# Performance work log

Hardware: AMD Instinct MI355X
Metric: run time of the kernel (lower is better)

## Reference

```python
import jax, jax.numpy as jnp
from jax import lax

D_MODEL = 2048
BATCH = 2
SEQ = 4096
DEPTH = 1

MLA_HEADS = 8
MLA_Q_RANK = 512
MLA_KV_RANK = 512
MLA_NOPE = 128
MLA_ROPE = 64
MLA_V = 128
ROPE_THETA = 10000.0
FOX_HEADS = 8
FOX_HEAD_DIM = 128
MIX_WIDTH = MLA_HEADS * MLA_V + FOX_HEADS * FOX_HEAD_DIM
Q_BLOCK = 128
OFF_CQ = 0
OFF_CKV = OFF_CQ + MLA_Q_RANK
OFF_KR = OFF_CKV + MLA_KV_RANK
OFF_FQ = OFF_KR + MLA_ROPE
OFF_FK = OFF_FQ + FOX_HEADS * FOX_HEAD_DIM
OFF_FV = OFF_FK + FOX_HEADS * FOX_HEAD_DIM
OFF_FF = OFF_FV + FOX_HEADS * FOX_HEAD_DIM
IN_WIDTH = OFF_FF + FOX_HEADS
PEER_HEADS = 8
PEER_NKEYS = 128
PEER_EXPERTS = PEER_NKEYS * PEER_NKEYS
PEER_KEY_DIM = 128
PEER_TOPK = 16
PEER_TOKEN_BLOCK = 128
PLE_DIM = 256
ALPHA = (2 * DEPTH) ** 0.25
BETA = (8 * DEPTH) ** -0.25
NORM_EPS = 1e-6
NEG_INF = -1e30


def layer_norm(x, g, b):
    xf = x.astype(jnp.float32)
    mu = jnp.mean(xf, axis=-1, keepdims=True)
    var = jnp.mean(jnp.square(xf - mu), axis=-1, keepdims=True)
    y = (xf - mu) * lax.rsqrt(var + NORM_EPS)
    return (y * g.astype(jnp.float32) + b.astype(jnp.float32)).astype(x.dtype)


def rms_norm(x, g):
    xf = x.astype(jnp.float32)
    y = xf * lax.rsqrt(jnp.mean(jnp.square(xf), axis=-1, keepdims=True) + NORM_EPS)
    return (y * g.astype(jnp.float32)).astype(x.dtype)


def rope(x, cos, sin):
    half = x.shape[-1] // 2
    x1, x2 = x[..., :half], x[..., half:]
    cos = cos.astype(x.dtype)
    sin = sin.astype(x.dtype)
    return jnp.concatenate([x1 * cos - x2 * sin, x1 * sin + x2 * cos], axis=-1)


def to_blocks(t):
    b, s = t.shape[0], t.shape[1]
    return jnp.swapaxes(t.reshape((b, s // Q_BLOCK, Q_BLOCK) + t.shape[2:]), 0, 1)


def from_blocks(t):
    t = jnp.swapaxes(t, 0, 1)
    return t.reshape((t.shape[0], t.shape[1] * t.shape[2]) + t.shape[3:])


def causal_mask(start, seq):
    q_idx = start + jnp.arange(Q_BLOCK)
    k_idx = jnp.arange(seq)
    return k_idx[None, :] <= q_idx[:, None]


def mla_attention(q_nope, q_rope, k_nope, k_rope, v):
    seq = q_nope.shape[1]
    scale = (MLA_NOPE + MLA_ROPE) ** -0.5
    starts = jnp.arange(seq // Q_BLOCK) * Q_BLOCK

    def one_block(args):
        qn, qr, start = args
        s = (jnp.einsum('bqhd,bkhd->bhqk', qn, k_nope, preferred_element_type=jnp.float32)
             + jnp.einsum('bqhr,bkr->bhqk', qr, k_rope, preferred_element_type=jnp.float32)) * scale
        s = jnp.where(causal_mask(start, seq), s, NEG_INF)
        pr = jax.nn.softmax(s, axis=-1).astype(v.dtype)
        return jnp.einsum('bhqk,bkhd->bqhd', pr, v)

    out = lax.map(one_block, (to_blocks(q_nope), to_blocks(q_rope), starts))
    return from_blocks(out)


def fox_attention(q, k, v, cum_log_f):
    seq = q.shape[1]
    scale = FOX_HEAD_DIM ** -0.5
    starts = jnp.arange(seq // Q_BLOCK) * Q_BLOCK
    f_k = jnp.transpose(cum_log_f, (0, 2, 1))

    def one_block(args):
        qb, fq, start = args
        s = jnp.einsum('bqhd,bkhd->bhqk', qb, k, preferred_element_type=jnp.float32) * scale
        s = s + jnp.transpose(fq, (0, 2, 1))[..., :, None] - f_k[:, :, None, :]
        s = jnp.where(causal_mask(start, seq), s, NEG_INF)
        pr = jax.nn.softmax(s, axis=-1).astype(v.dtype)
        return jnp.einsum('bhqk,bkhd->bqhd', pr, v)

    out = lax.map(one_block, (to_blocks(q), to_blocks(cum_log_f), starts))
    return from_blocks(out)


def peer(h, w_q, keys1, keys2, u_tab, v_tab):
    b, s, d = h.shape
    half = PEER_KEY_DIM // 2
    q = (h @ w_q).reshape(b, s, PEER_HEADS, PEER_KEY_DIM)
    s1 = jnp.einsum('bshd,hnd->bshn', q[..., :half], keys1, preferred_element_type=jnp.float32)
    s2 = jnp.einsum('bshd,hnd->bshn', q[..., half:], keys2, preferred_element_type=jnp.float32)
    v1, i1 = lax.top_k(s1, PEER_TOPK)
    v2, i2 = lax.top_k(s2, PEER_TOPK)
    n_cand = PEER_TOPK * PEER_TOPK
    cand = (v1[..., :, None] + v2[..., None, :]).reshape(b, s, PEER_HEADS, n_cand)
    cidx = (i1[..., :, None] * PEER_NKEYS + i2[..., None, :]).reshape(b, s, PEER_HEADS, n_cand)
    sc, pos = lax.top_k(cand, PEER_TOPK)
    eidx = jnp.take_along_axis(cidx, pos, axis=-1)
    gate = jax.nn.softmax(sc, axis=-1).astype(h.dtype)

    t = PEER_TOKEN_BLOCK
    n = (b * s) // t
    hb = h.reshape(n, t, d)
    eb = eidx.reshape(n, t, PEER_HEADS, PEER_TOPK)
    gb = gate.reshape(n, t, PEER_HEADS, PEER_TOPK)

    def one_block(args):
        hx, e, g = args
        u = u_tab[e]
        a = jnp.einsum('thkd,td->thk', u, hx)
        act = jax.nn.gelu(a, approximate=False) * g
        return jnp.einsum('thk,thkd->td', act, v_tab[e])

    return lax.map(one_block, (hb, eb, gb)).reshape(b, s, d)


def setup_inputs(seed: int = 0) -> dict:
    key = jax.random.key(seed)
    ks = jax.random.split(key, 24)
    f32 = jnp.float32

    def nrm(k, shape, scale):
        return jax.random.normal(k, shape, f32) * scale

    L = DEPTH
    return {
        "x": nrm(ks[0], (BATCH, SEQ, D_MODEL), 1.0),
        "p": nrm(ks[1], (DEPTH, BATCH, SEQ, PLE_DIM), 1.0),
        "positions": jnp.broadcast_to(jnp.arange(SEQ, dtype=jnp.int32)[None, :], (BATCH, SEQ)),
        "w_in": nrm(ks[2], (L, D_MODEL, IN_WIDTH), D_MODEL ** -0.5),
        "b_forget": 1.0 + nrm(ks[3], (L, FOX_HEADS), 0.5),
        "g_q_norm": 1.0 + nrm(ks[4], (L, MLA_Q_RANK), 0.02),
        "w_uq": nrm(ks[5], (L, MLA_Q_RANK, MLA_HEADS * (MLA_NOPE + MLA_ROPE)), MLA_Q_RANK ** -0.5),
        "g_kv_norm": 1.0 + nrm(ks[6], (L, MLA_KV_RANK), 0.02),
        "w_ukv": nrm(ks[7], (L, MLA_KV_RANK, MLA_HEADS * (MLA_NOPE + MLA_V)), MLA_KV_RANK ** -0.5),
        "w_out": nrm(ks[8], (L, MIX_WIDTH, D_MODEL), BETA * MIX_WIDTH ** -0.5),
        "ln1_g": 1.0 + nrm(ks[9], (L, D_MODEL), 0.02),
        "ln1_b": nrm(ks[10], (L, D_MODEL), 0.02),
        "peer_wq": nrm(ks[11], (L, D_MODEL, PEER_HEADS * PEER_KEY_DIM), D_MODEL ** -0.5),
        "peer_keys1": nrm(ks[12], (L, PEER_HEADS, PEER_NKEYS, PEER_KEY_DIM // 2), (PEER_KEY_DIM // 2) ** -0.5),
        "peer_keys2": nrm(ks[13], (L, PEER_HEADS, PEER_NKEYS, PEER_KEY_DIM // 2), (PEER_KEY_DIM // 2) ** -0.5),
        "peer_u": nrm(ks[14], (L, PEER_EXPERTS, D_MODEL), D_MODEL ** -0.5),
        "peer_v": nrm(ks[15], (L, PEER_EXPERTS, D_MODEL), BETA * PEER_HEADS ** -0.5),
        "ple_wgate": nrm(ks[16], (L, D_MODEL, D_MODEL), D_MODEL ** -0.5),
        "ple_wproj": nrm(ks[17], (L, PLE_DIM, D_MODEL), BETA * PLE_DIM ** -0.5),
        "ln2_g": 1.0 + nrm(ks[18], (L, D_MODEL), 0.02),
        "ln2_b": nrm(ks[19], (L, D_MODEL), 0.02),
    }


def reference(x, p, positions, w_in, b_forget, g_q_norm, w_uq, g_kv_norm, w_ukv, w_out,
              ln1_g, ln1_b, peer_wq, peer_keys1, peer_keys2, peer_u, peer_v,
              ple_wgate, ple_wproj, ln2_g, ln2_b):
    b, s, _ = x.shape
    inv_freq = 1.0 / (ROPE_THETA ** (jnp.arange(0, MLA_ROPE, 2, dtype=jnp.float32) / MLA_ROPE))
    ang = positions.astype(jnp.float32)[..., None] * inv_freq
    cos, sin = jnp.cos(ang), jnp.sin(ang)

    h = x
    for i in range(DEPTH):
        z = h @ w_in[i]

        cq = rms_norm(z[..., OFF_CQ:OFF_CKV], g_q_norm[i])
        q = (cq @ w_uq[i]).reshape(b, s, MLA_HEADS, MLA_NOPE + MLA_ROPE)
        q_nope = q[..., :MLA_NOPE]
        q_rope = rope(q[..., MLA_NOPE:], cos[:, :, None, :], sin[:, :, None, :])
        ckv = rms_norm(z[..., OFF_CKV:OFF_KR], g_kv_norm[i])
        kv = (ckv @ w_ukv[i]).reshape(b, s, MLA_HEADS, MLA_NOPE + MLA_V)
        k_nope, v_mla = kv[..., :MLA_NOPE], kv[..., MLA_NOPE:]
        k_rope = rope(z[..., OFF_KR:OFF_FQ], cos, sin)
        o_mla = mla_attention(q_nope, q_rope, k_nope, k_rope, v_mla).reshape(b, s, MLA_HEADS * MLA_V)

        fq = z[..., OFF_FQ:OFF_FK].reshape(b, s, FOX_HEADS, FOX_HEAD_DIM)
        fk = z[..., OFF_FK:OFF_FV].reshape(b, s, FOX_HEADS, FOX_HEAD_DIM)
        fv = z[..., OFF_FV:OFF_FF].reshape(b, s, FOX_HEADS, FOX_HEAD_DIM)
        log_f = jax.nn.log_sigmoid(z[..., OFF_FF:IN_WIDTH].astype(jnp.float32) + b_forget[i].astype(jnp.float32))
        cum_log_f = lax.cumsum(log_f, axis=1)
        o_fox = fox_attention(fq, fk, fv, cum_log_f).reshape(b, s, FOX_HEADS * FOX_HEAD_DIM)

        mix = jnp.concatenate([o_mla, o_fox], axis=-1) @ w_out[i]
        h = layer_norm(ALPHA * h + mix, ln1_g[i], ln1_b[i])

        ffn = peer(h, peer_wq[i], peer_keys1[i], peer_keys2[i], peer_u[i], peer_v[i])
        ple = (p[i] @ ple_wproj[i]) * jax.nn.sigmoid(h @ ple_wgate[i])
        h = layer_norm(ALPHA * h + ffn + ple, ln2_g[i], ln2_b[i])
    return h
```

## Files before the change

kernel.hip:

```cpp
#include <hip/hip_runtime.h>
#include <hip/hip_bf16.h>
#include <hip/hip_cooperative_groups.h>
#include <stdint.h>
#include <cstdio>
namespace cg = cooperative_groups;

typedef unsigned short u16;
typedef short bf16x8 __attribute__((ext_vector_type(8)));
typedef float f32x4 __attribute__((ext_vector_type(4)));
typedef unsigned u32x4 __attribute__((ext_vector_type(4)));
typedef unsigned u32x2 __attribute__((ext_vector_type(2)));

#ifndef SINGLE_LAUNCH
#define SINGLE_LAUNCH 1
#endif

constexpr int T_ = 8192, D_ = 2048, S_ = 4096, NB_ = 2;
constexpr int INW = 4168;
constexpr int NPH = 8;
constexpr float ALPHA = 1.189207115002721f;
constexpr float EPS = 1e-6f;
constexpr int SMEM_BYTES = 65536 + 1024;

constexpr size_t al256(size_t x) { return (x + 255) & ~(size_t)255; }
constexpr size_t O_CTR = 0;
constexpr size_t O_WINT = O_CTR + 16384;
constexpr size_t O_WUQT = O_WINT + al256((size_t)4224 * 2048 * 2);
constexpr size_t O_WUKVT = O_WUQT + al256((size_t)1536 * 512 * 2);
constexpr size_t O_WOUTT = O_WUKVT + al256((size_t)2048 * 512 * 2);
constexpr size_t O_WPQT = O_WOUTT + al256((size_t)2048 * 2048 * 2);
constexpr size_t O_WGT = O_WPQT + al256((size_t)1024 * 2048 * 2);
constexpr size_t O_WPT = O_WGT + al256((size_t)2048 * 2048 * 2);
constexpr size_t O_PB = O_WPT + al256((size_t)2048 * 256 * 2);
constexpr size_t O_UB = O_PB + al256((size_t)8192 * 256 * 2);
constexpr size_t O_VB = O_UB + 2048;
constexpr size_t O_OMIX = O_UB + al256((size_t)16384 * 4096);
constexpr size_t O_CS = O_OMIX + al256((size_t)8192 * 2048 * 2);
constexpr size_t O_US = O_CS + al256((size_t)8192 * 32 * 8);
constexpr size_t O_VS = O_US + al256((size_t)16384 * 4);
constexpr size_t O_REGB = O_VS + al256((size_t)16384 * 4);
constexpr size_t O_XB = O_REGB;
constexpr size_t O_CQB = O_XB + al256((size_t)8192 * 2048 * 2);
constexpr size_t O_CKVB = O_CQB + al256((size_t)8192 * 512 * 2);
constexpr size_t O_QM = O_CKVB + al256((size_t)8192 * 512 * 2);
constexpr size_t O_KM = O_QM + al256((size_t)8192 * 8 * 192 * 2);
constexpr size_t O_VMT = O_KM + al256((size_t)8192 * 8 * 192 * 2);
constexpr size_t O_QF = O_VMT + al256((size_t)8192 * 8 * 128 * 2);
constexpr size_t O_KF = O_QF + al256((size_t)8192 * 8 * 128 * 2);
constexpr size_t O_VFT = O_KF + al256((size_t)8192 * 8 * 128 * 2);
constexpr size_t O_LOGF = O_VFT + al256((size_t)8192 * 8 * 128 * 2);
constexpr size_t O_FK = O_LOGF + al256((size_t)16 * 4096 * 4);
constexpr size_t O_ENDB = O_FK + al256((size_t)16 * 4096 * 4);
constexpr size_t O_Y1 = O_REGB;
constexpr size_t O_H1B = O_Y1 + al256((size_t)8192 * 2048 * 4);
constexpr size_t O_PQ = O_H1B + al256((size_t)8192 * 2048 * 2);
constexpr size_t O_GATE = O_PQ + al256((size_t)8192 * 128 * 4);
constexpr size_t O_ENDB2 = O_GATE + al256((size_t)8192 * 128 * 4);
static_assert(O_ENDB2 <= O_ENDB, "region B reuse overflow");
static_assert(O_ENDB <= (size_t)500 * 1024 * 1024, "workspace too large");

struct Params {
  const float *x, *p; const int* positions;
  const float *w_in, *b_forget, *g_q, *w_uq, *g_kv, *w_ukv, *w_out, *ln1_g, *ln1_b;
  const float *peer_wq, *keys1, *keys2, *peer_u, *peer_v, *wgate, *wproj, *ln2_g, *ln2_b;
  float* out;
  char* ws;
#define WSP(type, name, off) __device__ __forceinline__ type* name() const { return (type*)(ws + (off)); }
  WSP(unsigned, ctr, O_CTR) WSP(u16, WinT, O_WINT) WSP(u16, WuqT, O_WUQT) WSP(u16, WukvT, O_WUKVT) WSP(u16, WoutT, O_WOUTT)
  WSP(u16, WpqT, O_WPQT) WSP(u16, WgT, O_WGT) WSP(u16, WpT, O_WPT) WSP(u16, pb, O_PB) WSP(unsigned char, Uq, O_UB) WSP(unsigned char, Vq, O_VB) WSP(float, Us, O_US) WSP(float, Vs, O_VS)
  WSP(u16, omix, O_OMIX) WSP(float2, cs, O_CS)
  WSP(u16, xb, O_XB) WSP(u16, cqb, O_CQB) WSP(u16, ckvb, O_CKVB) WSP(u16, Qm, O_QM) WSP(u16, Km, O_KM) WSP(u16, VmT, O_VMT)
  WSP(u16, Qf, O_QF) WSP(u16, Kf, O_KF) WSP(u16, VfT, O_VFT) WSP(float, logf, O_LOGF) WSP(float, Fk, O_FK)
  WSP(float, y1, O_Y1) WSP(u16, h1b, O_H1B) WSP(int, eidxG, O_PQ) WSP(float, gateG, O_GATE)
#undef WSP
};

__device__ __forceinline__ int TID() { int t = threadIdx.x; asm volatile("" : "+v"(t)); return t; }
__device__ __forceinline__ unsigned pk2(float lo, float hi) {
  unsigned r; asm volatile("v_cvt_pk_bf16_f32 %0, %1, %2" : "=v"(r) : "v"(lo), "v"(hi)); return r;
}
__device__ __forceinline__ u16 f2bf(float f) { return (u16)(pk2(f, 0.f) & 0xffffu); }
__device__ __forceinline__ float bf2f(u16 v) { return __uint_as_float(((unsigned)v) << 16); }
__device__ __forceinline__ float bflo(unsigned v) { return __uint_as_float(v << 16); }
__device__ __forceinline__ float bfhi(unsigned v) { return __uint_as_float(v & 0xffff0000u); }

template <int CTRL> __device__ __forceinline__ int dppi(int v) { return __builtin_amdgcn_update_dpp(0, v, CTRL, 0xF, 0xF, false); }
template <int CTRL> __device__ __forceinline__ float dppf(float v) { return __int_as_float(dppi<CTRL>(__float_as_int(v))); }
__device__ __forceinline__ float rdlane(float v, int l) { return __int_as_float(__builtin_amdgcn_readlane(__float_as_int(v), l)); }

__device__ __forceinline__ float row_sum(float v) {
  v += dppf<0xB1>(v); v += dppf<0x4E>(v); v += dppf<0x141>(v); v += dppf<0x140>(v); return v;
}
__device__ __forceinline__ float row_max(float v) {
  v = fmaxf(v, dppf<0xB1>(v)); v = fmaxf(v, dppf<0x4E>(v)); v = fmaxf(v, dppf<0x141>(v)); v = fmaxf(v, dppf<0x140>(v)); return v;
}
__device__ __forceinline__ float wave_sum(float v) {
  v = row_sum(v);
  return (rdlane(v, 0) + rdlane(v, 16)) + (rdlane(v, 32) + rdlane(v, 48));
}
__device__ __forceinline__ float wave_max(float v) {
  v = row_max(v);
  return fmaxf(fmaxf(rdlane(v, 0), rdlane(v, 16)), fmaxf(rdlane(v, 32), rdlane(v, 48)));
}
__device__ __forceinline__ unsigned wave_umax(unsigned v) {
  unsigned t;
  t = (unsigned)dppi<0xB1>((int)v); v = v > t ? v : t;
  t = (unsigned)dppi<0x4E>((int)v); v = v > t ? v : t;
  t = (unsigned)dppi<0x141>((int)v); v = v > t ? v : t;
  t = (unsigned)dppi<0x140>((int)v); v = v > t ? v : t;
  unsigned a = (unsigned)__builtin_amdgcn_readlane((int)v, 0), b = (unsigned)__builtin_amdgcn_readlane((int)v, 16);
  unsigned c = (unsigned)__builtin_amdgcn_readlane((int)v, 32), d = (unsigned)__builtin_amdgcn_readlane((int)v, 48);
  a = a > b ? a : b; c = c > d ? c : d; return a > c ? a : c;
}
__device__ __forceinline__ unsigned ordkey(float f) {
  unsigned u = __float_as_uint(f);
  return (u & 0x80000000u) ? ~u : (u | 0x80000000u);
}

__device__ __forceinline__ void quant_chunk(const Params& p, int chunk) {
  const int tid = TID(), lane = tid & 63, wid = tid >> 6;
#pragma unroll 1
  for (int i16 = 0; i16 < 16; ++i16) {
    const int r = chunk * 64 + wid * 16 + i16;
    const int tab = r >> 14, row = r & 16383;
    const float* src = (tab ? p.peer_v : p.peer_u) + (size_t)row * D_;
    unsigned* dst = (unsigned*)((tab ? p.Vq() : p.Uq()) + (size_t)row * 4096);
    float4 v[8];
    float am = 0.f;
#pragma unroll
    for (int i = 0; i < 8; ++i) {
      v[i] = *(const float4*)(src + (i * 64 + lane) * 4);
      am = fmaxf(am, fmaxf(fmaxf(fabsf(v[i].x), fabsf(v[i].y)), fmaxf(fabsf(v[i].z), fabsf(v[i].w))));
    }
    am = wave_max(am);
    const float qs = am > 0.f ? 224.f / am : 1.f;
#pragma unroll
    for (int i = 0; i < 8; ++i) {
      unsigned w = __builtin_amdgcn_cvt_pk_fp8_f32(v[i].x * qs, v[i].y * qs, 0, false);
      w = __builtin_amdgcn_cvt_pk_fp8_f32(v[i].z * qs, v[i].w * qs, w, true);
      dst[i * 64 + lane] = w;
    }
    if (lane == 0) (tab ? p.Vs() : p.Us())[row] = am > 0.f ? am / 224.f : 1.f;
  }
}

__device__ void transpose_cvt(const float* __restrict__ W, int ldw, int K, int src_col0, int ncols,
                              u16* __restrict__ WT, int dst_row0, const float* __restrict__ kscale,
                              float* tile, int bid, int nb) {
  const int tiles_k = K / 64, tiles_n = ncols / 64, tid = TID();
#pragma unroll 1
  for (int t = bid; t < tiles_k * tiles_n; t += nb) {
    const int tk = t % tiles_k, tn = t / tiles_k, k0 = tk * 64, n0 = tn * 64;
#pragma unroll
    for (int i = 0; i < 4; ++i) {
      const int r = (tid >> 4) + 16 * i, c = (tid & 15) * 4;
      const float4 v = *(const float4*)(W + (size_t)(k0 + r) * ldw + src_col0 + n0 + c);
      const float sc = kscale ? kscale[k0 + r] : 1.f;
      tile[r * 65 + c + 0] = v.x * sc; tile[r * 65 + c + 1] = v.y * sc;
      tile[r * 65 + c + 2] = v.z * sc; tile[r * 65 + c + 3] = v.w * sc;
    }
    __syncthreads();
    {
      const int n = tid >> 2, kk = (tid & 3) * 16;
      unsigned w[8];
#pragma unroll
      for (int e = 0; e < 8; ++e) w[e] = pk2(tile[(kk + 2 * e) * 65 + n], tile[(kk + 2 * e + 1) * 65 + n]);
      u32x4* dst = (u32x4*)(WT + (size_t)(dst_row0 + n0 + n) * K + k0 + kk);
      dst[0] = u32x4{w[0], w[1], w[2], w[3]};
      dst[1] = u32x4{w[4], w[5], w[6], w[7]};
    }
    __syncthreads();
  }
}

__device__ void cvt_bf16(const float* __restrict__ src, u16* __restrict__ dst, size_t n8, size_t gtid, size_t gthreads) {
  for (size_t i = gtid; i < n8; i += gthreads) {
    const float4 a = ((const float4*)src)[2 * i], b = ((const float4*)src)[2 * i + 1];
    ((u32x4*)dst)[i] = u32x4{pk2(a.x, a.y), pk2(a.z, a.w), pk2(b.x, b.y), pk2(b.z, b.w)};
  }
}

__device__ void phase_prep(const Params& p, char* smem, int bid, int nb) {
  const int tid = TID(), lane = tid & 63, wid = tid >> 6;
  float* tile = (float*)smem;
  if (bid == 0 && tid == 0) p.ctr()[0] = 0;
  transpose_cvt(p.w_in, INW, D_, 0, 1024, p.WinT(), 0, nullptr, tile, bid, nb);
  transpose_cvt(p.w_in, INW, D_, 1088, 3072, p.WinT(), 1024, nullptr, tile, bid, nb);
  transpose_cvt(p.w_in, INW, D_, 1024, 64, p.WinT(), 4096, nullptr, tile, bid, nb);
  transpose_cvt(p.w_uq, 1536, 512, 0, 1536, p.WuqT(), 0, p.g_q, tile, bid, nb);
  transpose_cvt(p.w_ukv, 2048, 512, 0, 2048, p.WukvT(), 0, p.g_kv, tile, bid, nb);
  transpose_cvt(p.w_out, 2048, 2048, 0, 2048, p.WoutT(), 0, nullptr, tile, bid, nb);
  transpose_cvt(p.peer_wq, 1024, 2048, 0, 1024, p.WpqT(), 0, nullptr, tile, bid, nb);
  transpose_cvt(p.wgate, 2048, 2048, 0, 2048, p.WgT(), 0, nullptr, tile, bid, nb);
  transpose_cvt(p.wproj, 2048, 256, 0, 2048, p.WpT(), 0, nullptr, tile, bid, nb);
  const size_t gtid = (size_t)bid * 256 + tid, gth = (size_t)nb * 256;
  for (size_t i = gtid; i < (size_t)64 * 2048 / 8; i += gth) ((u32x4*)(p.WinT() + (size_t)4160 * 2048))[i] = u32x4{0, 0, 0, 0};
  cvt_bf16(p.p, p.pb(), (size_t)T_ * 256 / 8, gtid, gth);
  for (size_t i = gtid; i < (size_t)T_ * 32; i += gth) {
    const int t = (int)(i >> 5), fi = (int)(i & 31);
    const float invf = 1.0f / powf(10000.0f, (float)(2 * fi) / 64.0f);
    const float ang = (float)p.positions[t] * invf;
    const double rev = (double)ang * 0.15915494309189535;
    const float fr = (float)(rev - rint(rev));
    p.cs()[i] = make_float2(__builtin_amdgcn_cosf(fr), __builtin_amdgcn_sinf(fr));
  }
  __syncthreads();
  float* wff = (float*)smem;
  for (int i = tid; i < 2048 * 2; i += 256) {
    const int k = i >> 1, hf = i & 1;
    *(float4*)(wff + k * 8 + hf * 4) = *(const float4*)(p.w_in + (size_t)k * INW + 4160 + hf * 4);
  }
  __syncthreads();
  for (int t = bid * 4 + wid; t < T_; t += nb * 4) {
    float a[8];
#pragma unroll
    for (int e = 0; e < 8; ++e) a[e] = 0.f;
#pragma unroll 1
    for (int i = 0; i < 4; ++i) {
      const int k = (i * 64 + lane) * 8;
      const float4 x0 = *(const float4*)(p.x + (size_t)t * D_ + k), x1 = *(const float4*)(p.x + (size_t)t * D_ + k + 4);
      *(u32x4*)(p.xb() + (size_t)t * D_ + k) = u32x4{pk2(x0.x, x0.y), pk2(x0.z, x0.w), pk2(x1.x, x1.y), pk2(x1.z, x1.w)};
      const float xs[8] = {x0.x, x0.y, x0.z, x0.w, x1.x, x1.y, x1.z, x1.w};
#pragma unroll
      for (int j = 0; j < 8; ++j) {
        const float4 w0 = *(const float4*)(wff + (k + j) * 8), w1 = *(const float4*)(wff + (k + j) * 8 + 4);
        a[0] += xs[j] * w0.x; a[1] += xs[j] * w0.y; a[2] += xs[j] * w0.z; a[3] += xs[j] * w0.w;
        a[4] += xs[j] * w1.x; a[5] += xs[j] * w1.y; a[6] += xs[j] * w1.z; a[7] += xs[j] * w1.w;
      }
    }
    float mine = 0.f;
#pragma unroll
    for (int e = 0; e < 8; ++e) { const float s = wave_sum(a[e]); if (lane == e) mine = s; }
    if (lane < 8) {
      const float z = mine + p.b_forget[lane];
      const float ls = fminf(z, 0.f) - log1pf(expf(-fabsf(z)));
      const int b = t >> 12, s = t & 4095;
      p.logf()[((size_t)(b * 8 + lane)) * S_ + s] = ls;
    }
  }
}

__device__ __forceinline__ void gemm_core(const u16* __restrict__ A, int lda, const u16* __restrict__ Bt, int ldb,
                                          int K, int brow, int bcol, char* smem, f32x4 (&acc)[4][4]) {
  const int tid = TID(), wid = tid >> 6, lane = tid & 63, wr = wid >> 1, wc = wid & 1, fr = lane & 15, fq = lane >> 4;
#pragma unroll
  for (int m = 0; m < 4; ++m)
#pragma unroll
    for (int n = 0; n < 4; ++n) acc[m][n] = f32x4{0.f, 0.f, 0.f, 0.f};
  const int nk = K / 64;
  const int srow = tid >> 3, sch = (tid & 7) ^ ((tid >> 4) & 7);
  const u16* ga = A + (size_t)(brow + srow) * lda + sch * 8;
  const u16* gb = Bt + (size_t)(bcol + srow) * ldb + sch * 8;
  char* sdst = smem + tid * 16;
  auto issue = [&](int kt, int st) {
    char* sa = sdst + st * 32768;
#pragma unroll
    for (int i = 0; i < 4; ++i) {
      __builtin_amdgcn_global_load_lds((const unsigned*)(ga + (size_t)i * 32 * lda + kt * 64), (unsigned*)(sa + i * 4096), 16, 0, 0);
      __builtin_amdgcn_global_load_lds((const unsigned*)(gb + (size_t)i * 32 * ldb + kt * 64), (unsigned*)(sa + 16384 + i * 4096), 16, 0, 0);
    }
  };
  const int fx = (fr >> 1) & 7;
  const int a0 = (wr * 64 + fr) * 128 + ((fq ^ fx) * 16), a1 = (wr * 64 + fr) * 128 + (((4 + fq) ^ fx) * 16);
  const int b0 = 16384 + (wc * 64 + fr) * 128 + ((fq ^ fx) * 16), b1 = 16384 + (wc * 64 + fr) * 128 + (((4 + fq) ^ fx) * 16);
  asm volatile("s_waitcnt vmcnt(0)" ::: "memory");
  __syncthreads();
  issue(0, 0);
#pragma unroll 1
  for (int kt = 0; kt < nk; ++kt) {
    asm volatile("s_waitcnt vmcnt(0)" ::: "memory");
    __builtin_amdgcn_s_barrier();
    asm volatile("" ::: "memory");
    if (kt + 1 < nk) issue(kt + 1, (kt + 1) & 1);
    const char* sb = smem + (kt & 1) * 32768;
    bf16x8 At[4], Bl[4], At2[4], Bl2[4];
#pragma unroll
    for (int m = 0; m < 4; ++m) At[m] = *reinterpret_cast<const bf16x8*>(sb + a0 + m * 2048);
#pragma unroll
    for (int n = 0; n < 4; ++n) Bl[n] = *reinterpret_cast<const bf16x8*>(sb + b0 + n * 2048);
#pragma unroll
    for (int m = 0; m < 4; ++m) At2[m] = *reinterpret_cast<const bf16x8*>(sb + a1 + m * 2048);
#pragma unroll
    for (int n = 0; n < 4; ++n) Bl2[n] = *reinterpret_cast<const bf16x8*>(sb + b1 + n * 2048);
#pragma unroll
    for (int m = 0; m < 4; ++m)
#pragma unroll
      for (int n = 0; n < 4; ++n) acc[m][n] = __builtin_amdgcn_mfma_f32_16x16x32_bf16(At[m], Bl[n], acc[m][n], 0, 0, 0);
#pragma unroll
    for (int m = 0; m < 4; ++m)
#pragma unroll
      for (int n = 0; n < 4; ++n) acc[m][n] = __builtin_amdgcn_mfma_f32_16x16x32_bf16(At2[m], Bl2[n], acc[m][n], 0, 0, 0);
  }
}

template <class Epi>
__device__ __forceinline__ void gemm128(const u16* __restrict__ A, int lda, const u16* __restrict__ Bt, int ldb,
                                        int K, int brow, int bcol, char* smem, Epi epi) {
  const int tid = TID(), wid = tid >> 6, lane = tid & 63, wr = wid >> 1, wc = wid & 1, fr = lane & 15, fq = lane >> 4;
  f32x4 acc[4][4];
  gemm_core(A, lda, Bt, ldb, K, brow, bcol, smem, acc);
  epi(acc, brow + wr * 64, bcol + wc * 64, fr, fq);
}

__device__ __forceinline__ int vblock(int bid, int nb) { return (nb & 7) ? bid : (bid & 7) * (nb >> 3) + (bid >> 3); }
__device__ __forceinline__ void tile_rc(int t, int Nt, int& tm, int& tn) {
  const int g = t / (8 * Nt), q = t % (8 * Nt);
  tn = q >> 3; tm = g * 8 + (q & 7);
}

__device__ void phase_inproj(const Params& p, char* smem, int bid, int nb) {
  const int ntn = 33, ntiles = 64 * ntn;
  for (int t = vblock(bid, nb); t < ntiles; t += nb) {
    int tm, tn; tile_rc(t, ntn, tm, tn);
    gemm128(p.xb(), D_, p.WinT(), D_, D_, tm * 128, tn * 128, smem,
      [&](f32x4 (&acc)[4][4], int row0, int col0, int fr, int fq) {
        if (col0 < 1024) {
          u16* dst = col0 < 512 ? p.cqb() : p.ckvb(); const int cb = col0 & 511;
#pragma unroll
          for (int m = 0; m < 4; ++m)
#pragma unroll
            for (int n = 0; n < 4; ++n)
#pragma unroll
              for (int j = 0; j < 4; ++j) {
                const int row = row0 + m * 16 + fq * 4 + j;
                dst[(size_t)row * 512 + cb + n * 16 + fr] = f2bf(acc[m][n][j]);
              }
        } else if (col0 < 3072) {
          int c = col0 - 1024; u16* dst = c < 1024 ? p.Qf() : p.Kf(); c &= 1023;
          const int hh = c >> 7, d0 = c & 127;
#pragma unroll
          for (int m = 0; m < 4; ++m)
#pragma unroll
            for (int n = 0; n < 4; ++n)
#pragma unroll
              for (int j = 0; j < 4; ++j) {
                const int row = row0 + m * 16 + fq * 4 + j, b = row >> 12, s = row & 4095;
                dst[((size_t)(b * 8 + hh) * S_ + s) * 128 + d0 + n * 16 + fr] = f2bf(acc[m][n][j]);
              }
        } else if (col0 < 4096) {
          const int c = col0 - 3072, hh = c >> 7, d0 = c & 127;
#pragma unroll
          for (int m = 0; m < 4; ++m)
#pragma unroll
            for (int n = 0; n < 4; ++n) {
              const int row = row0 + m * 16 + fq * 4, b = row >> 12, s = row & 4095, dv = d0 + n * 16 + fr;
              *(u32x2*)(p.VfT() + ((size_t)(b * 8 + hh) * 128 + dv) * S_ + s) =
                  u32x2{pk2(acc[m][n][0], acc[m][n][1]), pk2(acc[m][n][2], acc[m][n][3])};
            }
        } else if (col0 == 4096) {
#pragma unroll
          for (int m = 0; m < 4; ++m)
#pragma unroll
            for (int j = 0; j < 4; ++j) {
              const int row = row0 + m * 16 + fq * 4 + j, b = row >> 12, s = row & 4095;
#pragma unroll
              for (int n = 0; n < 2; ++n) {
                const int i = n * 16 + fr;
                const float2 cs = p.cs()[(size_t)row * 32 + i];
                const float x1 = acc[m][n][j], x2 = acc[m][n + 2][j];
                const u16 o1 = f2bf(x1 * cs.x - x2 * cs.y), o2 = f2bf(x1 * cs.y + x2 * cs.x);
                for (int hh = 0; hh < 8; ++hh) {
                  u16* kd = p.Km() + ((size_t)(b * 8 + hh) * S_ + s) * 192 + 128;
                  kd[i] = o1; kd[32 + i] = o2;
                }
              }
            }
        }
      });
  }
}

__device__ __forceinline__ void compute_rs(const u16* __restrict__ src, int brow, float* rsv) {
  const int tid = TID(), row = tid >> 1, hf = tid & 1;
  const u16* r = src + (size_t)(brow + row) * 512 + hf * 256;
  float ss = 0.f;
#pragma unroll 4
  for (int i = 0; i < 32; ++i) {
    const u32x4 v = *(const u32x4*)(r + i * 8);
#pragma unroll
    for (int w = 0; w < 4; ++w) { const float a = bflo(v[w]), b = bfhi(v[w]); ss += a * a + b * b; }
  }
  ss += dppf<0xB1>(ss);
  if (hf == 0) rsv[row] = rsqrtf(ss * (1.f / 512.f) + EPS);
}

__device__ void phase_up(const Params& p, char* smem, int bid, int nb) {
  float* rsv = (float*)(smem + 65536);
  const int nq = 64 * 12, nkv = 64 * 16, njobs = nq + nkv + 16;
  for (int t = vblock(bid, nb); t < njobs; t += nb) {
    if (t < nq) {
      int tm, tn; tile_rc(t, 12, tm, tn);
      compute_rs(p.cqb(), tm * 128, rsv);
      gemm128(p.cqb(), 512, p.WuqT(), 512, 512, tm * 128, tn * 128, smem,
        [&](f32x4 (&acc)[4][4], int row0, int col0, int fr, int fq) {
          const int hh = col0 / 192, off = col0 % 192;
          const int lr0 = row0 & 127;
          if (off < 128) {
#pragma unroll
            for (int m = 0; m < 4; ++m)
#pragma unroll
              for (int j = 0; j < 4; ++j) {
                const int lr = lr0 + m * 16 + fq * 4 + j, row = (row0 - lr0) + lr, b = row >> 12, s = row & 4095;
                const float rs = rsv[lr];
                u16* qd = p.Qm() + ((size_t)(b * 8 + hh) * S_ + s) * 192 + off;
#pragma unroll
                for (int n = 0; n < 4; ++n) qd[n * 16 + fr] = f2bf(acc[m][n][j] * rs);
              }
          } else {
#pragma unroll
            for (int m = 0; m < 4; ++m)
#pragma unroll
              for (int j = 0; j < 4; ++j) {
                const int lr = lr0 + m * 16 + fq * 4 + j, row = (row0 - lr0) + lr, b = row >> 12, s = row & 4095;
                const float rs = rsv[lr];
                u16* qd = p.Qm() + ((size_t)(b * 8 + hh) * S_ + s) * 192 + 128;
#pragma unroll
                for (int n = 0; n < 2; ++n) {
                  const int i = n * 16 + fr;
                  const float2 cs = p.cs()[(size_t)row * 32 + i];
                  const float x1 = acc[m][n][j] * rs, x2 = acc[m][n + 2][j] * rs;
                  qd[i] = f2bf(x1 * cs.x - x2 * cs.y); qd[32 + i] = f2bf(x1 * cs.y + x2 * cs.x);
                }
              }
          }
        });
      __syncthreads();
    } else if (t < nq + nkv) {
      int tm, tn; tile_rc(t - nq, 16, tm, tn);
      compute_rs(p.ckvb(), tm * 128, rsv);
      gemm128(p.ckvb(), 512, p.WukvT(), 512, 512, tm * 128, tn * 128, smem,
        [&](f32x4 (&acc)[4][4], int row0, int col0, int fr, int fq) {
          const int hh = col0 >> 8, off = col0 & 255;
          const int lr0 = row0 & 127;
          if (off < 128) {
#pragma unroll
            for (int m = 0; m < 4; ++m)
#pragma unroll
              for (int j = 0; j < 4; ++j) {
                const int lr = lr0 + m * 16 + fq * 4 + j, row = (row0 - lr0) + lr, b = row >> 12, s = row & 4095;
                const float rs = rsv[lr];
                u16* kd = p.Km() + ((size_t)(b * 8 + hh) * S_ + s) * 192 + off;
#pragma unroll
                for (int n = 0; n < 4; ++n) kd[n * 16 + fr] = f2bf(acc[m][n][j] * rs);
              }
          } else {
#pragma unroll
            for (int m = 0; m < 4; ++m) {
              const int lr = lr0 + m * 16 + fq * 4, row = (row0 - lr0) + lr, b = row >> 12, s = row & 4095;
              const float r0 = rsv[lr], r1 = rsv[lr + 1], r2 = rsv[lr + 2], r3 = rsv[lr + 3];
#pragma unroll
              for (int n = 0; n < 4; ++n) {
                const int dv = off - 128 + n * 16 + fr;
                *(u32x2*)(p.VmT() + ((size_t)(b * 8 + hh) * 128 + dv) * S_ + s) =
                    u32x2{pk2(acc[m][n][0] * r0, acc[m][n][1] * r1), pk2(acc[m][n][2] * r2, acc[m][n][3] * r3)};
              }
            }
          }
        });
      __syncthreads();
    } else {
      const int seq = t - nq - nkv;
      if ((TID() >> 6) == 0) {
        const int lane = TID() & 63;
        const float* src = p.logf() + (size_t)seq * S_ + lane * 64;
        float* dst = p.Fk() + (size_t)seq * S_ + lane * 64;
        float sum = 0.f;
        for (int i = 0; i < 16; ++i) { const float4 v = *(const float4*)(src + i * 4); sum += v.x; sum += v.y; sum += v.z; sum += v.w; }
        float inc = sum;
#pragma unroll
        for (int d = 1; d < 64; d <<= 1) { const float o = __shfl_up(inc, d, 64); if (lane >= d) inc += o; }
        float run = inc - sum;
        for (int i = 0; i < 16; ++i) {
          const float4 v = *(const float4*)(src + i * 4); float4 o;
          run += v.x; o.x = run; run += v.y; o.y = run; run += v.z; o.z = run; run += v.w; o.w = run;
          *(float4*)(dst + i * 4) = o;
        }
      }
    }
  }
}

#ifdef ATTN_NAIVE
__device__ void phase_attn_naive(const Params& p, char* smem, int bid, int nb) {
  const int tid = TID(), lane = tid & 63, wid = tid >> 6;
  const int per = NB_ * 8 * S_, nrows = 2 * per;
  for (int r = bid * 4 + wid; r < nrows; r += nb * 4) {
    const int type = r / per, rr = r % per, bh = rr / S_, s = rr % S_;
    const int DQ = type ? 128 : 192;
    const u16* Q = type ? p.Qf() + ((size_t)bh * S_ + s) * 128 : p.Qm() + ((size_t)bh * S_ + s) * 192;
    const u16* Kb = type ? p.Kf() + (size_t)bh * S_ * 128 : p.Km() + (size_t)bh * S_ * 192;
    const u16* VT = (type ? p.VfT() : p.VmT()) + (size_t)bh * 128 * S_;
    const float* F = p.Fk() + (size_t)bh * S_;
    const float scale = type ? 0.08838834764831845f : 0.07216878364870322f;
    float m = -1e30f, l = 0.f;
    float acc[128];
#pragma unroll
    for (int d = 0; d < 128; ++d) acc[d] = 0.f;
    const float fqv = type ? F[s] : 0.f;
    for (int k0 = 0; k0 <= s; k0 += 64) {
      const int key = k0 + lane; const bool valid = key <= s; const int keyc = valid ? key : s;
      const u16* kr = Kb + (size_t)keyc * DQ;
      float sc = 0.f;
      for (int d = 0; d < DQ; d += 8) {
        const u32x4 kv = *(const u32x4*)(kr + d), qv = *(const u32x4*)(Q + d);
#pragma unroll
        for (int w = 0; w < 4; ++w) sc += bflo(kv[w]) * bflo(qv[w]) + bfhi(kv[w]) * bfhi(qv[w]);
      }
      sc *= scale;
      if (type) sc += fqv - F[keyc];
      if (!valid) sc = -1e30f;
      const float mx = wave_max(sc), mn = fmaxf(m, mx), alpha = __expf(m - mn);
      const float pr = valid ? __expf(sc - mn) : 0.f;
      m = mn; l = l * alpha + pr;
#pragma unroll
      for (int d = 0; d < 128; ++d) acc[d] = acc[d] * alpha + pr * bf2f(VT[(size_t)d * S_ + keyc]);
    }
    const float inv = 1.f / wave_sum(l);
    float o0 = 0.f, o1 = 0.f;
#pragma unroll
    for (int d = 0; d < 128; ++d) {
      const float o = wave_sum(acc[d]) * inv;
      if (lane == (d & 63)) { if (d < 64) o0 = o; else o1 = o; }
    }
    const int b = bh >> 3, hh = bh & 7;
    u16* od = p.omix() + ((size_t)(b * S_ + s)) * 2048 + type * 1024 + hh * 128;
    od[lane] = f2bf(o0); od[64 + lane] = f2bf(o1);
  }
}

#endif
typedef float f32x16 __attribute__((ext_vector_type(16)));
template <int TYPE>
__device__ __forceinline__ void attn_item(const Params& p, char* smem, int bh, int qb) {
  constexpr int DQK = TYPE ? 128 : 192, NKS = DQK / 16, KSTR = DQK * 2 + 16, VSTR = 128;
  constexpr int KCH = DQK / 8, NKL = 64 * KCH / 256;
  constexpr float C2 = (TYPE ? 0.08838834764831845f : 0.07216878364870322f) * 1.4426950408889634f;
  char* sK = smem; char* sV = smem + 25600; float* sF = (float*)(smem + 25600 + 32768);
  const int tid = TID(), lane = tid & 63, wid = tid >> 6, c = lane & 31, hi = lane >> 5;
  const u16* Qb = (TYPE ? p.Qf() : p.Qm()) + (size_t)bh * S_ * DQK;
  const u16* Kb = (TYPE ? p.Kf() : p.Km()) + (size_t)bh * S_ * DQK;
  const u16* Vb = (TYPE ? p.VfT() : p.VmT()) + (size_t)bh * 128 * S_;
  const float* Fb = p.Fk() + (size_t)bh * S_;
  const int qrow = qb * 128 + wid * 32;
  bf16x8 qf[NKS];
#pragma unroll
  for (int ks = 0; ks < NKS; ++ks) qf[ks] = *(const bf16x8*)(Qb + (size_t)(qrow + c) * DQK + ks * 16 + hi * 8);
  f32x16 o[4];
#pragma unroll
  for (int db = 0; db < 4; ++db)
#pragma unroll
    for (int r = 0; r < 16; ++r) o[db][r] = 0.f;
  float m = -1e30f, l = 0.f;
  const int ntiles = 2 * qb + 2;
  u32x4 kreg[NKL];
  float4 freg = make_float4(0.f, 0.f, 0.f, 0.f);
  const unsigned koff = (unsigned)tid * 16u;
  auto load_k = [&](int kt) {
    const char* kb = (const char*)(Kb + (size_t)kt * 64 * DQK);
#pragma unroll
    for (int i = 0; i < NKL; ++i) kreg[i] = *(const u32x4*)(kb + i * 4096 + koff);
    if (TYPE) { if (tid < 16) freg = *(const float4*)(Fb + kt * 64 + tid * 4); }
  };
  const unsigned voff = (unsigned)((((tid >> 3) * S_) + (((tid & 7) ^ ((tid >> 4) & 7)) * 8)) * 2);
  auto load_v = [&](int kt) {
    const char* vb = (const char*)(Vb + kt * 64);
    char* dst = sV + (kt & 1) * 16384 + tid * 16;
#pragma unroll
    for (int i = 0; i < 4; ++i)
      __builtin_amdgcn_global_load_lds((const unsigned*)(vb + (size_t)i * 32 * S_ * 2 + voff), (unsigned*)(dst + i * 4096), 16, 0, 0);
  };
  auto store_tile = [&]() {
#pragma unroll
    for (int i = 0; i < NKL; ++i) { const int ch = tid + 256 * i, key = ch / KCH, dc = ch % KCH; *(u32x4*)(sK + key * KSTR + dc * 16) = kreg[i]; }
    if (TYPE) { if (tid < 16) { const float L2E = 1.4426950408889634f; *(float4*)(sF + tid * 4) = make_float4(freg.x * L2E, freg.y * L2E, freg.z * L2E, freg.w * L2E); } }
  };
  const int krow = (c & 19) | ((c & 4) << 1) | ((c & 8) >> 1);
  const char* ka0 = sK + krow * KSTR + hi * 16;
  const char* ka1 = ka0 + 32 * KSTR;
  const int vx = (c >> 1) & 7;
  int vo[2][2];
#pragma unroll
  for (int kb = 0; kb < 2; ++kb)
#pragma unroll
    for (int s2 = 0; s2 < 2; ++s2) vo[kb][s2] = c * VSTR + (((4 * kb + 2 * s2 + hi) ^ vx) * 16);
  load_k(0); load_v(0);
#pragma unroll 1
  for (int kt = 0; kt < ntiles; ++kt) {
    asm volatile("s_waitcnt vmcnt(0)" ::: "memory");
    __syncthreads();
    store_tile();
    __syncthreads();
    if (kt + 1 < ntiles) { load_k(kt + 1); load_v(kt + 1); }
    const int k0 = kt * 64;
    const char* sVc = sV + (kt & 1) * 16384;
    if (k0 <= qrow + 31) {
      f32x16 p0, p1;
#pragma unroll
      for (int r = 0; r < 16; ++r) { p0[r] = 0.f; p1[r] = 0.f; }
#pragma unroll
      for (int ks = 0; ks < NKS; ++ks) {
        const bf16x8 a0 = *(const bf16x8*)(ka0 + ks * 32), a1 = *(const bf16x8*)(ka1 + ks * 32);
        p0 = __builtin_amdgcn_mfma_f32_32x32x16_bf16(a0, qf[ks], p0, 0, 0, 0);
        p1 = __builtin_amdgcn_mfma_f32_32x32x16_bf16(a1, qf[ks], p1, 0, 0, 0);
      }
      if (TYPE) {
#pragma unroll
        for (int s = 0; s < 2; ++s) {
          const float4 f0 = *(const float4*)(sF + 16 * s + 8 * hi), f1 = *(const float4*)(sF + 16 * s + 8 * hi + 4);
          const float4 g0 = *(const float4*)(sF + 32 + 16 * s + 8 * hi), g1 = *(const float4*)(sF + 32 + 16 * s + 8 * hi + 4);
          p0[8 * s + 0] = p0[8 * s + 0] * C2 - f0.x; p0[8 * s + 1] = p0[8 * s + 1] * C2 - f0.y; p0[8 * s + 2] = p0[8 * s + 2] * C2 - f0.z; p0[8 * s + 3] = p0[8 * s + 3] * C2 - f0.w;
          p0[8 * s + 4] = p0[8 * s + 4] * C2 - f1.x; p0[8 * s + 5] = p0[8 * s + 5] * C2 - f1.y; p0[8 * s + 6] = p0[8 * s + 6] * C2 - f1.z; p0[8 * s + 7] = p0[8 * s + 7] * C2 - f1.w;
          p1[8 * s + 0] = p1[8 * s + 0] * C2 - g0.x; p1[8 * s + 1] = p1[8 * s + 1] * C2 - g0.y; p1[8 * s + 2] = p1[8 * s + 2] * C2 - g0.z; p1[8 * s + 3] = p1[8 * s + 3] * C2 - g0.w;
          p1[8 * s + 4] = p1[8 * s + 4] * C2 - g1.x; p1[8 * s + 5] = p1[8 * s + 5] * C2 - g1.y; p1[8 * s + 6] = p1[8 * s + 6] * C2 - g1.z; p1[8 * s + 7] = p1[8 * s + 7] * C2 - g1.w;
        }
      } else {
#pragma unroll
        for (int r = 0; r < 16; ++r) { p0[r] *= C2; p1[r] *= C2; }
      }
      if (k0 + 63 > qrow) {
        const int lim = qrow + c - k0 - 8 * hi;
        const float NEG = -__builtin_inff();
#pragma unroll
        for (int r = 0; r < 16; ++r) {
          const int kb = 16 * (r >> 3) + (r & 7);
          if (kb > lim) p0[r] = NEG;
          if (kb + 32 > lim) p1[r] = NEG;
        }
      }
      float mx = p0[0];
#pragma unroll
      for (int r = 1; r < 16; ++r) mx = fmaxf(mx, p0[r]);
#pragma unroll
      for (int r = 0; r < 16; ++r) mx = fmaxf(mx, p1[r]);
      {
        auto rr = __builtin_amdgcn_permlane32_swap(__float_as_uint(mx), __float_as_uint(mx), false, false);
        mx = fmaxf(__uint_as_float(rr[0]), __uint_as_float(rr[1]));
      }
      const float mn = fmaxf(m, mx);
      const float alpha = __builtin_amdgcn_exp2f(m - mn);
      m = mn;
      if (!__all(alpha == 1.f)) {
#pragma unroll
        for (int db = 0; db < 4; ++db)
#pragma unroll
          for (int r = 0; r < 16; ++r) o[db][r] *= alpha;
      }
      float ps = 0.f;
#pragma unroll
      for (int r = 0; r < 16; ++r) { p0[r] = __builtin_amdgcn_exp2f(p0[r] - mn); p1[r] = __builtin_amdgcn_exp2f(p1[r] - mn); ps += p0[r] + p1[r]; }
      l = l * alpha + ps;
      bf16x8 pa[2][2];
#pragma unroll
      for (int s = 0; s < 2; ++s) {
        u32x4 w0 = {pk2(p0[8 * s + 0], p0[8 * s + 1]), pk2(p0[8 * s + 2], p0[8 * s + 3]), pk2(p0[8 * s + 4], p0[8 * s + 5]), pk2(p0[8 * s + 6], p0[8 * s + 7])};
        u32x4 w1 = {pk2(p1[8 * s + 0], p1[8 * s + 1]), pk2(p1[8 * s + 2], p1[8 * s + 3]), pk2(p1[8 * s + 4], p1[8 * s + 5]), pk2(p1[8 * s + 6], p1[8 * s + 7])};
        pa[0][s] = *reinterpret_cast<bf16x8*>(&w0); pa[1][s] = *reinterpret_cast<bf16x8*>(&w1);
      }
#pragma unroll
      for (int db = 0; db < 4; ++db)
#pragma unroll
        for (int kb = 0; kb < 2; ++kb)
#pragma unroll
          for (int s = 0; s < 2; ++s) {
            const bf16x8 av = *(const bf16x8*)(sVc + db * 32 * VSTR + vo[kb][s]);
            o[db] = __builtin_amdgcn_mfma_f32_32x32x16_bf16(av, pa[kb][s], o[db], 0, 0, 0);
          }
    }
  }
  {
    auto rr = __builtin_amdgcn_permlane32_swap(__float_as_uint(l), __float_as_uint(l), false, false);
    const float inv = 1.f / (__uint_as_float(rr[0]) + __uint_as_float(rr[1]));
    const int b = bh >> 3, hh = bh & 7;
    u16* od = p.omix() + ((size_t)(b * S_ + qrow + c)) * 2048 + TYPE * 1024 + hh * 128 + 4 * hi;
#pragma unroll
    for (int db = 0; db < 4; ++db)
#pragma unroll
      for (int g = 0; g < 4; ++g)
        *(u32x2*)(od + 32 * db + 8 * g) = u32x2{pk2(o[db][4 * g] * inv, o[db][4 * g + 1] * inv), pk2(o[db][4 * g + 2] * inv, o[db][4 * g + 3] * inv)};
  }
}

__device__ void phase_attn(const Params& p, char* smem, int bid, int nb) {
  int* sItem = (int*)(smem + 60000);
  const int x = bid & 7;
  unsigned* q = p.ctr() + 32 + x;
  for (;;) {
    __syncthreads();
    if (TID() == 0) *sItem = (int)atomicAdd(q, 1u);
    __syncthreads();
    const int item = *sItem;
    if (item >= 128) break;
    const int qb = 31 - (item >> 2), r = item & 3, type = r >> 1, bh = x + 8 * (r & 1);
    if (type == 0) attn_item<0>(p, smem, bh, qb); else attn_item<1>(p, smem, bh, qb);
  }
  unsigned* qc = p.ctr() + 48;
  for (;;) {
    __syncthreads();
    if (TID() == 0) *sItem = (int)atomicAdd(qc, 1u);
    __syncthreads();
    const int chunk = *sItem;
    if (chunk >= 512) break;
    quant_chunk(p, chunk);
  }
}

__device__ void phase_outproj(const Params& p, char* smem, int bid, int nb) {
  const int ntiles = 64 * 16;
  for (int t = vblock(bid, nb); t < ntiles; t += nb) {
    int tm, tn; tile_rc(t, 16, tm, tn);
    gemm128(p.omix(), D_, p.WoutT(), D_, D_, tm * 128, tn * 128, smem,
      [&](f32x4 (&acc)[4][4], int row0, int col0, int fr, int fq) {
#pragma unroll
        for (int m = 0; m < 4; ++m)
#pragma unroll
          for (int n = 0; n < 4; ++n)
#pragma unroll
            for (int j = 0; j < 4; ++j) {
              const size_t idx = (size_t)(row0 + m * 16 + fq * 4 + j) * D_ + col0 + n * 16 + fr;
              p.y1()[idx] = ALPHA * p.x[idx] + acc[m][n][j];
            }
      });
  }
}

__device__ void phase_ln1(const Params& p, int bid, int nb) {
  const int lane = TID() & 63, wid = TID() >> 6;
  for (int t = bid * 4 + wid; t < T_; t += nb * 4) {
    float* row = p.y1() + (size_t)t * D_;
    float4 v[8];
    float sum = 0.f;
#pragma unroll
    for (int i = 0; i < 8; ++i) { v[i] = *(const float4*)(row + (i * 64 + lane) * 4); sum += (v[i].x + v[i].y) + (v[i].z + v[i].w); }
    const float mu = wave_sum(sum) * (1.f / D_);
    float sq = 0.f;
#pragma unroll
    for (int i = 0; i < 8; ++i) {
      v[i].x -= mu; v[i].y -= mu; v[i].z -= mu; v[i].w -= mu;
      sq += (v[i].x * v[i].x + v[i].y * v[i].y) + (v[i].z * v[i].z + v[i].w * v[i].w);
    }
    const float rstd = rsqrtf(wave_sum(sq) * (1.f / D_) + EPS);
#pragma unroll
    for (int i = 0; i < 8; ++i) {
      const int c = (i * 64 + lane) * 4;
      const float4 g = *(const float4*)(p.ln1_g + c), bb = *(const float4*)(p.ln1_b + c);
      float4 o; o.x = v[i].x * rstd * g.x + bb.x; o.y = v[i].y * rstd * g.y + bb.y; o.z = v[i].z * rstd * g.z + bb.z; o.w = v[i].w * rstd * g.w + bb.w;
      *(float4*)(row + c) = o;
      *(u32x2*)(p.h1b() + (size_t)t * D_ + c) = u32x2{pk2(o.x, o.y), pk2(o.z, o.w)};
    }
  }
}

__device__ __forceinline__ void ins16(unsigned (&t)[16], unsigned x) {
#pragma unroll
  for (int i = 0; i < 16; ++i) { const unsigned hi = t[i] > x ? t[i] : x; x = t[i] > x ? x : t[i]; t[i] = hi; }
}
__device__ __forceinline__ void ins16p(unsigned (&ck)[16], int (&ce)[16], unsigned x, int xe) {
#pragma unroll
  for (int i = 0; i < 16; ++i) {
    const bool sw = x > ck[i];
    const unsigned nk = sw ? x : ck[i], nx = sw ? ck[i] : x;
    const int ne = sw ? xe : ce[i], nxe = sw ? ce[i] : xe;
    ck[i] = nk; x = nx; ce[i] = ne; xe = nxe;
  }
}
__device__ __forceinline__ float unordkey(unsigned k) { return __uint_as_float((k & 0x80000000u) ? (k & 0x7fffffffu) : ~k); }

__device__ __forceinline__ void route_tile(const Params& p, char* smem, f32x4 (&acc)[4][4], int tm, int h) {
  const int tid = TID(), wid = tid >> 6, lane = tid & 63, wr = wid >> 1, wc = wid & 1, fr = lane & 15, fq = lane >> 4;
  __syncthreads();
  float* Qw = (float*)smem + wid * (64 * 65);
#pragma unroll
  for (int m = 0; m < 4; ++m)
#pragma unroll
    for (int n = 0; n < 4; ++n)
#pragma unroll
      for (int j = 0; j < 4; ++j) Qw[(m * 16 + fq * 4 + j) * 65 + n * 16 + fr] = acc[m][n][j];
  asm volatile("s_waitcnt lgkmcnt(0)" ::: "memory");
  float q[64];
#pragma unroll
  for (int d = 0; d < 64; ++d) q[d] = Qw[lane * 65 + d];
  __syncthreads();
  {
    float* ks = (float*)smem;
#pragma unroll
    for (int i = 0; i < 16; ++i) {
      const int idx = (i * 256 + tid) * 4;
      const float* src = (idx < 8192 ? p.keys1 : p.keys2) + (size_t)h * 8192 + (idx & 8191);
      *(float4*)(ks + idx) = *(const float4*)src;
    }
  }
  __syncthreads();
  unsigned t[16];
#pragma unroll
  for (int i = 0; i < 16; ++i) t[i] = 0u;
  {
    const float* kb = (const float*)smem + wc * 8192;
#pragma unroll 1
    for (int n = 0; n < 128; ++n) {
      float d0 = 0.f, d1 = 0.f, d2 = 0.f, d3 = 0.f;
#pragma unroll
      for (int i = 0; i < 16; ++i) {
        const float4 kv = *(const float4*)(kb + n * 64 + i * 4);
        d0 += kv.x * q[4 * i]; d1 += kv.y * q[4 * i + 1]; d2 += kv.z * q[4 * i + 2]; d3 += kv.w * q[4 * i + 3];
      }
      const float sc = (d0 + d1) + (d2 + d3);
      ins16(t, (ordkey(sc) & ~127u) | (unsigned)(127 - n));
    }
  }
  __syncthreads();
  unsigned* L = (unsigned*)smem;
#pragma unroll
  for (int r = 0; r < 16; ++r) L[(wc * 16 + r) * 128 + wr * 64 + lane] = t[r];
  __syncthreads();
  if (wid < 2) {
    const int tok = wid * 64 + lane;
    unsigned ck[16]; int ce[16];
#pragma unroll
    for (int i = 0; i < 16; ++i) { ck[i] = 0u; ce[i] = 0; }
#pragma unroll 1
    for (int a = 0; a < 16; ++a) {
      const unsigned ka = L[a * 128 + tok];
      const int i1a = (127 - (int)(ka & 127u)) * 128; const float v1a = unordkey(ka & ~127u);
      const int nbm1 = (int)((0x1112347FULL >> (4 * a)) & 15ULL);
#pragma unroll 1
      for (int b = 0; b <= nbm1; ++b) {
        const unsigned kb = L[(16 + b) * 128 + tok];
        const int i2b = 127 - (int)(kb & 127u); const float v2b = unordkey(kb & ~127u);
        ins16p(ck, ce, ordkey(v1a + v2b), i1a + i2b);
      }
    }
    float ex[16], sum = 0.f;
    const float mx = unordkey(ck[0]);
#pragma unroll
    for (int r = 0; r < 16; ++r) { ex[r] = __expf(unordkey(ck[r]) - mx); sum += ex[r]; }
    const float inv = 1.f / sum;
    const size_t o = ((size_t)(tm * 128 + tok) * 8 + h) * 16;
    int* ed = p.eidxG() + o; float* gd = p.gateG() + o;
#pragma unroll
    for (int r = 0; r < 16; r += 4) {
      *(int4*)(ed + r) = make_int4(ce[r], ce[r + 1], ce[r + 2], ce[r + 3]);
      *(float4*)(gd + r) = make_float4(ex[r] * inv, ex[r + 1] * inv, ex[r + 2] * inv, ex[r + 3] * inv);
    }
  }
}

__device__ void phase_mid(const Params& p, char* smem, int bid, int nb) {
  const int ng = 64 * 16, nq = 64 * 8;
  for (int t = vblock(bid, nb); t < ng + nq; t += nb) {
    if (t < ng) {
      int tm, tn; tile_rc(t, 16, tm, tn);
      f32x4 pacc[4][4], acc[4][4];
      gemm_core(p.pb(), 256, p.WpT(), 256, 256, tm * 128, tn * 128, smem, pacc);
      gemm_core(p.h1b(), D_, p.WgT(), D_, D_, tm * 128, tn * 128, smem, acc);
      {
        const int tid = TID(), wid = tid >> 6, lane = tid & 63, wr = wid >> 1, wc = wid & 1, fr = lane & 15, fq = lane >> 4;
        const size_t base = (size_t)(tm * 128 + wr * 64 + fq * 4) * D_ + tn * 128 + wc * 64 + fr;
        const float* yb = p.y1() + base;
        float* ob = p.out + base;
#pragma unroll
        for (int m = 0; m < 4; ++m) {
#pragma unroll
          for (int n = 0; n < 4; ++n)
#pragma unroll
            for (int j = 0; j < 4; ++j) {
              const int o = (m * 16 + j) * D_ + n * 16;
              const float sg = 1.f / (1.f + __expf(-acc[m][n][j]));
              ob[o] = ALPHA * yb[o] + pacc[m][n][j] * sg;
            }
        }
      }
    } else {
      int tm, tn; tile_rc(t - ng, 8, tm, tn);
      f32x4 acc[4][4];
      gemm_core(p.h1b(), D_, p.WpqT(), D_, D_, tm * 128, tn * 128, smem, acc);
      route_tile(p, smem, acc, tm, tn);
    }
  }
}

__device__ __forceinline__ float gelu_exact(float a) {
  const float x = fabsf(a) * 0.7071067811865476f;
  const float t = __builtin_amdgcn_rcpf(1.f + 0.3275911f * x);
  const float poly = t * (0.254829592f + t * (-0.284496736f + t * (1.421413741f + t * (-1.453152027f + t * 1.061405429f))));
  const float er = 1.f - poly * __expf(-x * x);
  return 0.5f * a * (1.f + (a < 0.f ? -er : er));
}

template <int NPER, int IDXMASK>
__device__ __forceinline__ int top16(unsigned (&k)[NPER], int lane) {
  int mine = 0;
#pragma unroll 1
  for (int r = 0; r < 16; ++r) {
    unsigned loc = k[0];
#pragma unroll
    for (int i = 1; i < NPER; ++i) loc = loc > k[i] ? loc : k[i];
    const unsigned best = wave_umax(loc);
#pragma unroll
    for (int i = 0; i < NPER; ++i) if (k[i] == best) k[i] = 0u;
    if (lane == r) mine = IDXMASK - (int)(best & (unsigned)IDXMASK);
  }
  return mine;
}

__device__ void phase_peer(const Params& p, char* smem, int bid, int nb) {
  const int tid = TID(), lane = tid & 63, wid = tid >> 6;
  float* qs = (float*)smem;
  float* sc = (float*)(smem + 8192);
  int* eidx = (int*)(smem + 24576);
  float* gts = (float*)(smem + 32768);
  for (int it = bid; it < T_ / 16; it += nb) {
    const int t0 = it * 16;
#pragma unroll
    for (int i = 0; i < 2; ++i) {
      const int idx = (i * 256 + tid) * 4;
      *(int4*)(eidx + idx) = *(const int4*)(p.eidxG() + (size_t)t0 * 128 + idx);
      *(float4*)(gts + idx) = *(const float4*)(p.gateG() + (size_t)t0 * 128 + idx);
    }
    __syncthreads();
    for (int ti = 0; ti < 4; ++ti) {
      const int tok = wid * 4 + ti, t = t0 + tok;
      typedef float f32x2 __attribute__((ext_vector_type(2)));
      float hreg[32], o[32];
#pragma unroll
      for (int c = 0; c < 2; ++c)
#pragma unroll
        for (int q = 0; q < 2; ++q) {
          const u32x4 hv = *(const u32x4*)(p.h1b() + (size_t)t * D_ + (c * 64 + lane) * 16 + q * 8);
#pragma unroll
          for (int w = 0; w < 4; ++w) { hreg[c * 16 + q * 8 + 2 * w] = bflo(hv[w]); hreg[c * 16 + q * 8 + 2 * w + 1] = bfhi(hv[w]); }
        }
#pragma unroll
      for (int i = 0; i < 32; ++i) o[i] = 0.f;
      const float* Us = p.Us(); const float* Vs = p.Vs();
      const unsigned char* Uq = p.Uq() + lane * 16; const unsigned char* Vq = p.Vq() + lane * 16;
      const int* ep = eidx + tok * 128; const float* gp = gts + tok * 128;
      u32x4 urA[2][2], vrA[2][2], urB[2][2], vrB[2][2];
      float gA[2], suA[2], svA[2], gB[2], suB[2], svB[2];
#define PEER_LOAD(UR, VR, G, SU, SV, J0)                                                              \
      _Pragma("unroll") for (int jj = 0; jj < 2; ++jj) {                                                \
        const int e = __builtin_amdgcn_readfirstlane(ep[(J0) + jj]);                                    \
        G[jj] = gp[(J0) + jj]; SU[jj] = Us[e]; SV[jj] = Vs[e];                                          \
        const unsigned char* up = Uq + (size_t)e * 4096; const unsigned char* vp = up + 2048;           \
        UR[jj][0] = *(const u32x4*)(up); UR[jj][1] = *(const u32x4*)(up + 1024);                        \
        VR[jj][0] = *(const u32x4*)(vp); VR[jj][1] = *(const u32x4*)(vp + 1024);                        \
      }
#define PEER_COMPUTE(UR, VR, G, SU, SV)                                                                 \
      _Pragma("unroll") for (int jj = 0; jj < 2; ++jj) {                                                \
        float d0 = 0.f, d1 = 0.f;                                                                       \
        _Pragma("unroll") for (int c = 0; c < 2; ++c)                                                   \
          _Pragma("unroll") for (int w = 0; w < 4; ++w) {                                               \
            const f32x2 lo = __builtin_amdgcn_cvt_pk_f32_fp8(UR[jj][c][w], false), hi2 = __builtin_amdgcn_cvt_pk_f32_fp8(UR[jj][c][w], true); \
            d0 += lo[0] * hreg[c * 16 + 4 * w]; d1 += lo[1] * hreg[c * 16 + 4 * w + 1];                \
            d0 += hi2[0] * hreg[c * 16 + 4 * w + 2]; d1 += hi2[1] * hreg[c * 16 + 4 * w + 3];          \
          }                                                                                             \
        const float av = wave_sum(d0 + d1) * SU[jj];                                                    \
        const float act = gelu_exact(av) * G[jj] * SV[jj];                                              \
        _Pragma("unroll") for (int c = 0; c < 2; ++c)                                                   \
          _Pragma("unroll") for (int w = 0; w < 4; ++w) {                                               \
            const f32x2 lo = __builtin_amdgcn_cvt_pk_f32_fp8(VR[jj][c][w], false), hi2 = __builtin_amdgcn_cvt_pk_f32_fp8(VR[jj][c][w], true); \
            o[c * 16 + 4 * w] += act * lo[0]; o[c * 16 + 4 * w + 1] += act * lo[1];                    \
            o[c * 16 + 4 * w + 2] += act * hi2[0]; o[c * 16 + 4 * w + 3] += act * hi2[1];              \
          }                                                                                             \
      }
      PEER_LOAD(urA, vrA, gA, suA, svA, 0)
#pragma unroll 1
      for (int j0 = 0; j0 < 128; j0 += 4) {
        PEER_LOAD(urB, vrB, gB, suB, svB, j0 + 2)
        PEER_COMPUTE(urA, vrA, gA, suA, svA)
        if (j0 + 4 < 128) { PEER_LOAD(urA, vrA, gA, suA, svA, j0 + 4) }
        PEER_COMPUTE(urB, vrB, gB, suB, svB)
      }
#undef PEER_LOAD
#undef PEER_COMPUTE
      float* orow = p.out + (size_t)t * D_;
      float sum = 0.f;
#pragma unroll
      for (int c = 0; c < 2; ++c)
#pragma unroll
        for (int q = 0; q < 4; ++q) {
          const float4 r0 = *(const float4*)(orow + (c * 64 + lane) * 16 + q * 4);
          o[c * 16 + q * 4 + 0] += r0.x; o[c * 16 + q * 4 + 1] += r0.y; o[c * 16 + q * 4 + 2] += r0.z; o[c * 16 + q * 4 + 3] += r0.w;
        }
#pragma unroll
      for (int i = 0; i < 32; ++i) sum += o[i];
      const float mu = wave_sum(sum) * (1.f / D_);
      float sq = 0.f;
#pragma unroll
      for (int i = 0; i < 32; ++i) { o[i] -= mu; sq += o[i] * o[i]; }
      const float rstd = rsqrtf(wave_sum(sq) * (1.f / D_) + EPS);
#pragma unroll
      for (int c = 0; c < 2; ++c)
#pragma unroll
        for (int q = 0; q < 4; ++q) {
          const int col = (c * 64 + lane) * 16 + q * 4;
          const float4 g0 = *(const float4*)(p.ln2_g + col), b0 = *(const float4*)(p.ln2_b + col);
          float4 w0;
          w0.x = o[c * 16 + q * 4 + 0] * rstd * g0.x + b0.x; w0.y = o[c * 16 + q * 4 + 1] * rstd * g0.y + b0.y;
          w0.z = o[c * 16 + q * 4 + 2] * rstd * g0.z + b0.z; w0.w = o[c * 16 + q * 4 + 3] * rstd * g0.w + b0.w;
          *(float4*)(orow + col) = w0;
        }
    }
    __syncthreads();
  }
}

template <int PH>
__device__ __forceinline__ void run_phase(const Params& p, char* smem, int bid, int nb) {
  if constexpr (PH == 0) phase_prep(p, smem, bid, nb);
  if constexpr (PH == 1) phase_inproj(p, smem, bid, nb);
  if constexpr (PH == 2) phase_up(p, smem, bid, nb);
#ifdef ATTN_NAIVE
  if constexpr (PH == 3) phase_attn_naive(p, smem, bid, nb);
#else
  if constexpr (PH == 3) phase_attn(p, smem, bid, nb);
#endif
  if constexpr (PH == 4) phase_outproj(p, smem, bid, nb);
  if constexpr (PH == 5) phase_ln1(p, bid, nb);
  if constexpr (PH == 6) phase_mid(p, smem, bid, nb);
  if constexpr (PH == 7) phase_peer(p, smem, bid, nb);
}

template <int PH>
__global__ void __launch_bounds__(256, 2) phase_kernel(Params p) {
  __shared__ __attribute__((aligned(16))) char smem[SMEM_BYTES];
  run_phase<PH>(p, smem, blockIdx.x, gridDim.x);
}

#define BW_CENSUS(j) (256 + (j) * 32)
#define BW_XSUB(j) (256 + 512 + (j) * 32)
#define BW_XGEN(j) (256 + 1024 + (j) * 32)
#define BW_TOP (256 + 1536)
#define BW_TOPGEN (256 + 1568)
__device__ __forceinline__ unsigned bw_ld(unsigned* p) { return __hip_atomic_load(p, __ATOMIC_RELAXED, __HIP_MEMORY_SCOPE_AGENT); }
__device__ __forceinline__ unsigned bw_add(unsigned* p, unsigned v) { return __hip_atomic_fetch_add(p, v, __ATOMIC_RELAXED, __HIP_MEMORY_SCOPE_AGENT); }
__device__ __forceinline__ unsigned xcc_id() { return (unsigned)__builtin_amdgcn_s_getreg((3 << 11) | 20) & 0xFu; }

__device__ __forceinline__ void grid_barrier(unsigned* bar, unsigned* st  ) {
  asm volatile("s_waitcnt vmcnt(0)" ::: "memory");
  __syncthreads();
  if (threadIdx.x == 0) {
    __builtin_amdgcn_s_waitcnt(0);
    const unsigned x = xcc_id();
    unsigned nloc = st[0], nx = st[1];
    if (nloc == 0u) {
      const unsigned G = gridDim.x;
      for (;;) {
        unsigned sum = 0u, cnt = 0u, mine = 0u;
#pragma unroll
        for (unsigned j = 0; j < 16; ++j) { const unsigned c = bw_ld(&bar[BW_CENSUS(j)]); sum += c; cnt += (c > 0u) ? 1u : 0u; mine = (j == x) ? c : mine; }
        nloc = mine; nx = cnt;
        if (sum == G) break;
        __builtin_amdgcn_s_sleep(1);
      }
      st[0] = nloc; st[1] = nx;
    }
    const unsigned old = bw_add(&bar[BW_XSUB(x)], 1u);
    const unsigned gen = old / nloc;
    if (old + 1u == (gen + 1u) * nloc) {
      __builtin_amdgcn_fence(__ATOMIC_RELEASE, "agent");
      asm volatile("s_waitcnt vmcnt(0)" ::: "memory");
      const unsigned og = bw_add(&bar[BW_TOP], 1u);
      const unsigned tg = og / nx;
      if (og + 1u == (tg + 1u) * nx) bw_add(&bar[BW_TOPGEN], 1u);
      else while (bw_ld(&bar[BW_TOPGEN]) == tg) __builtin_amdgcn_s_sleep(1);
      __builtin_amdgcn_fence(__ATOMIC_ACQUIRE, "agent");
      bw_add(&bar[BW_XGEN(x)], 1u);
      asm volatile("s_waitcnt vmcnt(0)" ::: "memory");
    } else {
      while (bw_ld(&bar[BW_XGEN(x)]) == gen) __builtin_amdgcn_s_sleep(1);
      __builtin_amdgcn_fence(__ATOMIC_ACQUIRE, "agent");
      asm volatile("s_waitcnt vmcnt(0)" ::: "memory");
    }
  }
  __syncthreads();
}

#if SINGLE_LAUNCH
typedef const __attribute__((address_space(4))) unsigned long long* kargp_t;
static_assert(sizeof(Params) % 8 == 0, "Params must be a pack of 8-byte fields");
#define RUN_PHASE(N) run_phase<N>(p_, smem, bid, nb);
__global__ void __launch_bounds__(256, 2) fwd_kernel(Params p_) {
  __shared__ __attribute__((aligned(16))) char smem[SMEM_BYTES + 64];
  const int bid = blockIdx.x, nb = gridDim.x;
  unsigned* bar = (unsigned*)(p_.ws + O_CTR);
  unsigned* st = (unsigned*)(smem + SMEM_BYTES);
  if (threadIdx.x == 0) { st[0] = 0u; st[1] = 0u; (void)bw_add(&bar[BW_CENSUS(xcc_id())], 1u); }
  if (p_.out == nullptr) cg::this_grid().sync();
  RUN_PHASE(0) grid_barrier(bar, st);
  RUN_PHASE(1) grid_barrier(bar, st);
  RUN_PHASE(2) grid_barrier(bar, st);
  RUN_PHASE(3) grid_barrier(bar, st);
  RUN_PHASE(4) grid_barrier(bar, st);
  RUN_PHASE(5) grid_barrier(bar, st);
  RUN_PHASE(6) grid_barrier(bar, st);
  RUN_PHASE(7)
}
#endif

extern "C" void kernel_launch(void* const* d_in, const int* in_sizes, int n_in, void* d_out, int out_size,
                              void* d_ws, size_t ws_size, hipStream_t stream) {
  (void)in_sizes; (void)n_in; (void)out_size; (void)ws_size;
  Params p{};
  p.x = (const float*)d_in[0]; p.p = (const float*)d_in[1]; p.positions = (const int*)d_in[2];
  p.w_in = (const float*)d_in[3]; p.b_forget = (const float*)d_in[4]; p.g_q = (const float*)d_in[5];
  p.w_uq = (const float*)d_in[6]; p.g_kv = (const float*)d_in[7]; p.w_ukv = (const float*)d_in[8];
  p.w_out = (const float*)d_in[9]; p.ln1_g = (const float*)d_in[10]; p.ln1_b = (const float*)d_in[11];
  p.peer_wq = (const float*)d_in[12]; p.keys1 = (const float*)d_in[13]; p.keys2 = (const float*)d_in[14];
  p.peer_u = (const float*)d_in[15]; p.peer_v = (const float*)d_in[16]; p.wgate = (const float*)d_in[17];
  p.wproj = (const float*)d_in[18]; p.ln2_g = (const float*)d_in[19]; p.ln2_b = (const float*)d_in[20];
  p.out = (float*)d_out;
  p.ws = (char*)d_ws;

  static int grid_blocks = 0;
  if (!grid_blocks) {
    int dev = 0, cus = 0, per_cu = 0;
    (void)hipGetDevice(&dev);
    (void)hipDeviceGetAttribute(&cus, hipDeviceAttributeMultiprocessorCount, dev);
#if SINGLE_LAUNCH
    (void)hipOccupancyMaxActiveBlocksPerMultiprocessor(&per_cu, fwd_kernel, 256, 0);
#else
    per_cu = 2;
#endif
    if (per_cu > 2) per_cu = 2;
    if (per_cu < 1) per_cu = 1;
    grid_blocks = cus * per_cu;
  }
#if SINGLE_LAUNCH
  (void)hipMemsetAsync(d_ws, 0, 16384, stream);
  void* args[] = {&p};
  hipError_t e = hipLaunchCooperativeKernel((void*)fwd_kernel, dim3(grid_blocks), dim3(256), args, 0, stream);
  if (e != hipSuccess) fprintf(stderr, "cooperative launch failed: %s (grid %d)\n", hipGetErrorString(e), grid_blocks);
#else
  phase_kernel<0><<<grid_blocks, 256, 0, stream>>>(p);
  phase_kernel<1><<<grid_blocks, 256, 0, stream>>>(p);
  phase_kernel<2><<<grid_blocks, 256, 0, stream>>>(p);
  phase_kernel<3><<<grid_blocks, 256, 0, stream>>>(p);
  phase_kernel<4><<<grid_blocks, 256, 0, stream>>>(p);
  phase_kernel<5><<<grid_blocks, 256, 0, stream>>>(p);
  phase_kernel<6><<<grid_blocks, 256, 0, stream>>>(p);
  phase_kernel<7><<<grid_blocks, 256, 0, stream>>>(p);
#endif
}
```

Measured before the change: 1.736 ms.

## Move to 512-thread blocks with 256x256 GEMM tiles and split-K rope-key projection

Raises the block size from 256 to 512 threads (one block per CU) with 130KB of LDS, and rewrites the GEMM core to use 256x256 tiles over 8 waves. Every phase is adjusted to the new block size. The PLE projection GEMM moves from the mid phase into the up phase and is stored as bf16. The rope-key columns of the input projection are computed with split-K and atomicAdd into an fp32 buffer, then rotated and scattered. The larger tiles aim to raise data reuse and cut tile count, but they lower occupancy, add atomics, and risk imbalance across blocks.

```diff
diff --git a/kernel.hip b/kernel.hip
--- a/kernel.hip
+++ b/kernel.hip
@@ -20,12 +20,13 @@
 constexpr int NPH = 8;
 constexpr float ALPHA = 1.189207115002721f;
 constexpr float EPS = 1e-6f;
-constexpr int SMEM_BYTES = 65536 + 1024;
+constexpr int NT = 512;
+constexpr int SMEM_BYTES = 133120;
 
 constexpr size_t al256(size_t x) { return (x + 255) & ~(size_t)255; }
 constexpr size_t O_CTR = 0;
 constexpr size_t O_WINT = O_CTR + 16384;
-constexpr size_t O_WUQT = O_WINT + al256((size_t)4224 * 2048 * 2);
+constexpr size_t O_WUQT = O_WINT + al256((size_t)4352 * 2048 * 2);
 constexpr size_t O_WUKVT = O_WUQT + al256((size_t)1536 * 512 * 2);
 constexpr size_t O_WOUTT = O_WUKVT + al256((size_t)2048 * 512 * 2);
 constexpr size_t O_WPQT = O_WOUTT + al256((size_t)2048 * 2048 * 2);
@@ -36,7 +37,8 @@
 constexpr size_t O_VB = O_UB + 2048;
 constexpr size_t O_OMIX = O_UB + al256((size_t)16384 * 4096);
 constexpr size_t O_CS = O_OMIX + al256((size_t)8192 * 2048 * 2);
-constexpr size_t O_US = O_CS + al256((size_t)8192 * 32 * 8);
+constexpr size_t O_PROJB = O_CS + al256((size_t)8192 * 32 * 8);
+constexpr size_t O_US = O_PROJB + al256((size_t)8192 * 2048 * 2);
 constexpr size_t O_VS = O_US + al256((size_t)16384 * 4);
 constexpr size_t O_REGB = O_VS + al256((size_t)16384 * 4);
 constexpr size_t O_XB = O_REGB;
@@ -50,7 +52,8 @@
 constexpr size_t O_VFT = O_KF + al256((size_t)8192 * 8 * 128 * 2);
 constexpr size_t O_LOGF = O_VFT + al256((size_t)8192 * 8 * 128 * 2);
 constexpr size_t O_FK = O_LOGF + al256((size_t)16 * 4096 * 4);
-constexpr size_t O_ENDB = O_FK + al256((size_t)16 * 4096 * 4);
+constexpr size_t O_KRS = O_FK + al256((size_t)16 * 4096 * 4);
+constexpr size_t O_ENDB = O_KRS + al256((size_t)8192 * 64 * 4);
 constexpr size_t O_Y1 = O_REGB;
 constexpr size_t O_H1B = O_Y1 + al256((size_t)8192 * 2048 * 4);
 constexpr size_t O_PQ = O_H1B + al256((size_t)8192 * 2048 * 2);
@@ -68,9 +71,9 @@
 #define WSP(type, name, off) __device__ __forceinline__ type* name() const { return (type*)(ws + (off)); }
   WSP(unsigned, ctr, O_CTR) WSP(u16, WinT, O_WINT) WSP(u16, WuqT, O_WUQT) WSP(u16, WukvT, O_WUKVT) WSP(u16, WoutT, O_WOUTT)
   WSP(u16, WpqT, O_WPQT) WSP(u16, WgT, O_WGT) WSP(u16, WpT, O_WPT) WSP(u16, pb, O_PB) WSP(unsigned char, Uq, O_UB) WSP(unsigned char, Vq, O_VB) WSP(float, Us, O_US) WSP(float, Vs, O_VS)
-  WSP(u16, omix, O_OMIX) WSP(float2, cs, O_CS)
+  WSP(u16, omix, O_OMIX) WSP(float2, cs, O_CS) WSP(u16, projb, O_PROJB)
   WSP(u16, xb, O_XB) WSP(u16, cqb, O_CQB) WSP(u16, ckvb, O_CKVB) WSP(u16, Qm, O_QM) WSP(u16, Km, O_KM) WSP(u16, VmT, O_VMT)
-  WSP(u16, Qf, O_QF) WSP(u16, Kf, O_KF) WSP(u16, VfT, O_VFT) WSP(float, logf, O_LOGF) WSP(float, Fk, O_FK)
+  WSP(u16, Qf, O_QF) WSP(u16, Kf, O_KF) WSP(u16, VfT, O_VFT) WSP(float, logf, O_LOGF) WSP(float, Fk, O_FK) WSP(float, krsum, O_KRS)
   WSP(float, y1, O_Y1) WSP(u16, h1b, O_H1B) WSP(int, eidxG, O_PQ) WSP(float, gateG, O_GATE)
 #undef WSP
 };
@@ -120,8 +123,8 @@
 __device__ __forceinline__ void quant_chunk(const Params& p, int chunk) {
   const int tid = TID(), lane = tid & 63, wid = tid >> 6;
 #pragma unroll 1
-  for (int i16 = 0; i16 < 16; ++i16) {
-    const int r = chunk * 64 + wid * 16 + i16;
+  for (int i16 = 0; i16 < 8; ++i16) {
+    const int r = chunk * 64 + wid * 8 + i16;
     const int tab = r >> 14, row = r & 16383;
     const float* src = (tab ? p.peer_v : p.peer_u) + (size_t)row * D_;
     unsigned* dst = (unsigned*)((tab ? p.Vq() : p.Uq()) + (size_t)row * 4096);
@@ -152,8 +155,8 @@
   for (int t = bid; t < tiles_k * tiles_n; t += nb) {
     const int tk = t % tiles_k, tn = t / tiles_k, k0 = tk * 64, n0 = tn * 64;
 #pragma unroll
-    for (int i = 0; i < 4; ++i) {
-      const int r = (tid >> 4) + 16 * i, c = (tid & 15) * 4;
+    for (int i = 0; i < 2; ++i) {
+      const int r = (tid >> 4) + 32 * i, c = (tid & 15) * 4;
       const float4 v = *(const float4*)(W + (size_t)(k0 + r) * ldw + src_col0 + n0 + c);
       const float sc = kscale ? kscale[k0 + r] : 1.f;
       tile[r * 65 + c + 0] = v.x * sc; tile[r * 65 + c + 1] = v.y * sc;
@@ -161,13 +164,11 @@
     }
     __syncthreads();
     {
-      const int n = tid >> 2, kk = (tid & 3) * 16;
-      unsigned w[8];
-#pragma unroll
-      for (int e = 0; e < 8; ++e) w[e] = pk2(tile[(kk + 2 * e) * 65 + n], tile[(kk + 2 * e + 1) * 65 + n]);
-      u32x4* dst = (u32x4*)(WT + (size_t)(dst_row0 + n0 + n) * K + k0 + kk);
-      dst[0] = u32x4{w[0], w[1], w[2], w[3]};
-      dst[1] = u32x4{w[4], w[5], w[6], w[7]};
+      const int n = tid >> 3, kk = (tid & 7) * 8;
+      unsigned w[4];
+#pragma unroll
+      for (int e = 0; e < 4; ++e) w[e] = pk2(tile[(kk + 2 * e) * 65 + n], tile[(kk + 2 * e + 1) * 65 + n]);
+      *(u32x4*)(WT + (size_t)(dst_row0 + n0 + n) * K + k0 + kk) = u32x4{w[0], w[1], w[2], w[3]};
     }
     __syncthreads();
   }
@@ -193,9 +194,10 @@
   transpose_cvt(p.peer_wq, 1024, 2048, 0, 1024, p.WpqT(), 0, nullptr, tile, bid, nb);
   transpose_cvt(p.wgate, 2048, 2048, 0, 2048, p.WgT(), 0, nullptr, tile, bid, nb);
   transpose_cvt(p.wproj, 2048, 256, 0, 2048, p.WpT(), 0, nullptr, tile, bid, nb);
-  const size_t gtid = (size_t)bid * 256 + tid, gth = (size_t)nb * 256;
-  for (size_t i = gtid; i < (size_t)64 * 2048 / 8; i += gth) ((u32x4*)(p.WinT() + (size_t)4160 * 2048))[i] = u32x4{0, 0, 0, 0};
+  const size_t gtid = (size_t)bid * NT + tid, gth = (size_t)nb * NT;
+  for (size_t i = gtid; i < (size_t)192 * 2048 / 8; i += gth) ((u32x4*)(p.WinT() + (size_t)4160 * 2048))[i] = u32x4{0, 0, 0, 0};
   cvt_bf16(p.p, p.pb(), (size_t)T_ * 256 / 8, gtid, gth);
+  for (size_t i = gtid; i < (size_t)T_ * 64 / 4; i += gth) ((float4*)p.krsum())[i] = make_float4(0.f, 0.f, 0.f, 0.f);
   for (size_t i = gtid; i < (size_t)T_ * 32; i += gth) {
     const int t = (int)(i >> 5), fi = (int)(i & 31);
     const float invf = 1.0f / powf(10000.0f, (float)(2 * fi) / 64.0f);
@@ -206,12 +208,12 @@
   }
   __syncthreads();
   float* wff = (float*)smem;
-  for (int i = tid; i < 2048 * 2; i += 256) {
+  for (int i = tid; i < 2048 * 2; i += NT) {
     const int k = i >> 1, hf = i & 1;
     *(float4*)(wff + k * 8 + hf * 4) = *(const float4*)(p.w_in + (size_t)k * INW + 4160 + hf * 4);
   }
   __syncthreads();
-  for (int t = bid * 4 + wid; t < T_; t += nb * 4) {
+  for (int t = bid * 8 + wid; t < T_; t += nb * 8) {
     float a[8];
 #pragma unroll
     for (int e = 0; e < 8; ++e) a[e] = 0.f;
@@ -240,29 +242,35 @@
   }
 }
 
+template <int WM, int WN>
 __device__ __forceinline__ void gemm_core(const u16* __restrict__ A, int lda, const u16* __restrict__ Bt, int ldb,
-                                          int K, int brow, int bcol, char* smem, f32x4 (&acc)[4][4]) {
-  const int tid = TID(), wid = tid >> 6, lane = tid & 63, wr = wid >> 1, wc = wid & 1, fr = lane & 15, fq = lane >> 4;
-#pragma unroll
-  for (int m = 0; m < 4; ++m)
-#pragma unroll
-    for (int n = 0; n < 4; ++n) acc[m][n] = f32x4{0.f, 0.f, 0.f, 0.f};
+                                          int K, int brow, int bcol, char* smem, f32x4 (&acc)[4 / WM][4][4]) {
+  constexpr int MS = 4 / WM, BN = 64 * WN, NBL = BN / 64;
+  static_assert(WM * WN == 8, "8 waves");
+  const int tid = TID(), wid = tid >> 6, lane = tid & 63, wr = wid / WN, wc = wid % WN, fr = lane & 15, fq = lane >> 4;
+#pragma unroll
+  for (int h = 0; h < MS; ++h)
+#pragma unroll
+    for (int m = 0; m < 4; ++m)
+#pragma unroll
+      for (int n = 0; n < 4; ++n) acc[h][m][n] = f32x4{0.f, 0.f, 0.f, 0.f};
   const int nk = K / 64;
   const int srow = tid >> 3, sch = (tid & 7) ^ ((tid >> 4) & 7);
   const u16* ga = A + (size_t)(brow + srow) * lda + sch * 8;
   const u16* gb = Bt + (size_t)(bcol + srow) * ldb + sch * 8;
   char* sdst = smem + tid * 16;
   auto issue = [&](int kt, int st) {
-    char* sa = sdst + st * 32768;
-#pragma unroll
-    for (int i = 0; i < 4; ++i) {
-      __builtin_amdgcn_global_load_lds((const unsigned*)(ga + (size_t)i * 32 * lda + kt * 64), (unsigned*)(sa + i * 4096), 16, 0, 0);
-      __builtin_amdgcn_global_load_lds((const unsigned*)(gb + (size_t)i * 32 * ldb + kt * 64), (unsigned*)(sa + 16384 + i * 4096), 16, 0, 0);
-    }
+    char* sa = sdst + st * 65536;
+#pragma unroll
+    for (int i = 0; i < 4; ++i)
+      __builtin_amdgcn_global_load_lds((const unsigned*)(ga + (size_t)i * 64 * lda + kt * 64), (unsigned*)(sa + i * 8192), 16, 0, 0);
+#pragma unroll
+    for (int i = 0; i < NBL; ++i)
+      __builtin_amdgcn_global_load_lds((const unsigned*)(gb + (size_t)i * 64 * ldb + kt * 64), (unsigned*)(sa + 32768 + i * 8192), 16, 0, 0);
   };
   const int fx = (fr >> 1) & 7;
-  const int a0 = (wr * 64 + fr) * 128 + ((fq ^ fx) * 16), a1 = (wr * 64 + fr) * 128 + (((4 + fq) ^ fx) * 16);
-  const int b0 = 16384 + (wc * 64 + fr) * 128 + ((fq ^ fx) * 16), b1 = 16384 + (wc * 64 + fr) * 128 + (((4 + fq) ^ fx) * 16);
+  const int arow = (wr * (256 / WM) + fr) * 128, brw = 32768 + (wc * 64 + fr) * 128;
+  const int c0 = (fq ^ fx) * 16, c1 = ((4 + fq) ^ fx) * 16;
   asm volatile("s_waitcnt vmcnt(0)" ::: "memory");
   __syncthreads();
   issue(0, 0);
@@ -272,34 +280,36 @@
     __builtin_amdgcn_s_barrier();
     asm volatile("" ::: "memory");
     if (kt + 1 < nk) issue(kt + 1, (kt + 1) & 1);
-    const char* sb = smem + (kt & 1) * 32768;
-    bf16x8 At[4], Bl[4], At2[4], Bl2[4];
-#pragma unroll
-    for (int m = 0; m < 4; ++m) At[m] = *reinterpret_cast<const bf16x8*>(sb + a0 + m * 2048);
-#pragma unroll
-    for (int n = 0; n < 4; ++n) Bl[n] = *reinterpret_cast<const bf16x8*>(sb + b0 + n * 2048);
-#pragma unroll
-    for (int m = 0; m < 4; ++m) At2[m] = *reinterpret_cast<const bf16x8*>(sb + a1 + m * 2048);
-#pragma unroll
-    for (int n = 0; n < 4; ++n) Bl2[n] = *reinterpret_cast<const bf16x8*>(sb + b1 + n * 2048);
-#pragma unroll
-    for (int m = 0; m < 4; ++m)
-#pragma unroll
-      for (int n = 0; n < 4; ++n) acc[m][n] = __builtin_amdgcn_mfma_f32_16x16x32_bf16(At[m], Bl[n], acc[m][n], 0, 0, 0);
-#pragma unroll
-    for (int m = 0; m < 4; ++m)
-#pragma unroll
-      for (int n = 0; n < 4; ++n) acc[m][n] = __builtin_amdgcn_mfma_f32_16x16x32_bf16(At2[m], Bl2[n], acc[m][n], 0, 0, 0);
-  }
-}
-
-template <class Epi>
-__device__ __forceinline__ void gemm128(const u16* __restrict__ A, int lda, const u16* __restrict__ Bt, int ldb,
-                                        int K, int brow, int bcol, char* smem, Epi epi) {
-  const int tid = TID(), wid = tid >> 6, lane = tid & 63, wr = wid >> 1, wc = wid & 1, fr = lane & 15, fq = lane >> 4;
-  f32x4 acc[4][4];
-  gemm_core(A, lda, Bt, ldb, K, brow, bcol, smem, acc);
-  epi(acc, brow + wr * 64, bcol + wc * 64, fr, fq);
+    const char* sb = smem + (kt & 1) * 65536;
+#pragma unroll
+    for (int ks = 0; ks < 2; ++ks) {
+      const int co = ks ? c1 : c0;
+      bf16x8 Bl[4];
+#pragma unroll
+      for (int n = 0; n < 4; ++n) Bl[n] = *reinterpret_cast<const bf16x8*>(sb + brw + co + n * 2048);
+#pragma unroll
+      for (int h = 0; h < MS; ++h) {
+        bf16x8 At[4];
+#pragma unroll
+        for (int m = 0; m < 4; ++m) At[m] = *reinterpret_cast<const bf16x8*>(sb + arow + co + (h * 4 + m) * 2048);
+#pragma unroll
+        for (int m = 0; m < 4; ++m)
+#pragma unroll
+          for (int n = 0; n < 4; ++n) acc[h][m][n] = __builtin_amdgcn_mfma_f32_16x16x32_bf16(At[m], Bl[n], acc[h][m][n], 0, 0, 0);
+      }
+    }
+  }
+}
+
+template <int WM, int WN, class Epi>
+__device__ __forceinline__ void gemm_tile(const u16* __restrict__ A, int lda, const u16* __restrict__ Bt, int ldb,
+                                          int K, int brow, int bcol, char* smem, Epi epi) {
+  constexpr int MS = 4 / WM;
+  const int tid = TID(), wid = tid >> 6, lane = tid & 63, wr = wid / WN, wc = wid % WN, fr = lane & 15, fq = lane >> 4;
+  f32x4 acc[MS][4][4];
+  gemm_core<WM, WN>(A, lda, Bt, ldb, K, brow, bcol, smem, acc);
+#pragma unroll
+  for (int h = 0; h < MS; ++h) epi(acc[h], brow + wr * (256 / WM) + h * 64, bcol + wc * 64, fr, fq);
 }
 
 __device__ __forceinline__ int vblock(int bid, int nb) { return (nb & 7) ? bid : (bid & 7) * (nb >> 3) + (bid >> 3); }
@@ -309,10 +319,29 @@
 }
 
 __device__ void phase_inproj(const Params& p, char* smem, int bid, int nb) {
-  const int ntn = 33, ntiles = 64 * ntn;
-  for (int t = vblock(bid, nb); t < ntiles; t += nb) {
+  const int ntn = 16, ntiles = 32 * ntn;
+  for (int t = vblock(bid, nb); t < ntiles + 256; t += nb) {
+    if (t >= ntiles) {
+      const int idx = t - ntiles, tm = idx >> 3, ks = idx & 7;
+      f32x4 acc[2][4][4];
+      gemm_core<2, 4>(p.xb() + ks * 256, D_, p.WinT() + ks * 256, D_, 256, tm * 256, 4096, smem, acc);
+      const int tid = TID(), wid = tid >> 6, lane = tid & 63, wr = wid >> 2, wc = wid & 3, fr = lane & 15, fq = lane >> 4;
+      if (wc == 0) {
+#pragma unroll
+        for (int h = 0; h < 2; ++h) {
+          float* kd = p.krsum() + (size_t)(tm * 256 + wr * 128 + h * 64 + fq * 4) * 64 + fr;
+#pragma unroll
+          for (int m = 0; m < 4; ++m)
+#pragma unroll
+            for (int n = 0; n < 4; ++n)
+#pragma unroll
+              for (int j = 0; j < 4; ++j) atomicAdd(kd + (m * 16 + j) * 64 + n * 16, acc[h][m][n][j]);
+        }
+      }
+      continue;
+    }
     int tm, tn; tile_rc(t, ntn, tm, tn);
-    gemm128(p.xb(), D_, p.WinT(), D_, D_, tm * 128, tn * 128, smem,
+    gemm_tile<2, 4>(p.xb(), D_, p.WinT(), D_, D_, tm * 256, tn * 256, smem,
       [&](f32x4 (&acc)[4][4], int row0, int col0, int fr, int fq) {
         if (col0 < 1024) {
           u16* dst = col0 < 512 ? p.cqb() : p.ckvb(); const int cb = col0 & 511;
@@ -385,16 +414,16 @@
 }
 
 __device__ void phase_up(const Params& p, char* smem, int bid, int nb) {
-  float* rsv = (float*)(smem + 65536);
-  const int nq = 64 * 12, nkv = 64 * 16, njobs = nq + nkv + 16;
+  float* rsv = (float*)(smem + 131072);
+  const int nq = 32 * 6, nkv = 32 * 8, npj = 32 * 8, ngm = nq + nkv + npj, njobs = ngm + 16 + 32;
   for (int t = vblock(bid, nb); t < njobs; t += nb) {
     if (t < nq) {
-      int tm, tn; tile_rc(t, 12, tm, tn);
-      compute_rs(p.cqb(), tm * 128, rsv);
-      gemm128(p.cqb(), 512, p.WuqT(), 512, 512, tm * 128, tn * 128, smem,
+      int tm, tn; tile_rc(t, 6, tm, tn);
+      compute_rs(p.cqb(), tm * 256, rsv);
+      gemm_tile<2, 4>(p.cqb(), 512, p.WuqT(), 512, 512, tm * 256, tn * 256, smem,
         [&](f32x4 (&acc)[4][4], int row0, int col0, int fr, int fq) {
           const int hh = col0 / 192, off = col0 % 192;
-          const int lr0 = row0 & 127;
+          const int lr0 = row0 & 255;
           if (off < 128) {
 #pragma unroll
             for (int m = 0; m < 4; ++m)
@@ -426,12 +455,12 @@
         });
       __syncthreads();
     } else if (t < nq + nkv) {
-      int tm, tn; tile_rc(t - nq, 16, tm, tn);
-      compute_rs(p.ckvb(), tm * 128, rsv);
-      gemm128(p.ckvb(), 512, p.WukvT(), 512, 512, tm * 128, tn * 128, smem,
+      int tm, tn; tile_rc(t - nq, 8, tm, tn);
+      compute_rs(p.ckvb(), tm * 256, rsv);
+      gemm_tile<2, 4>(p.ckvb(), 512, p.WukvT(), 512, 512, tm * 256, tn * 256, smem,
         [&](f32x4 (&acc)[4][4], int row0, int col0, int fr, int fq) {
           const int hh = col0 >> 8, off = col0 & 255;
-          const int lr0 = row0 & 127;
+          const int lr0 = row0 & 255;
           if (off < 128) {
 #pragma unroll
             for (int m = 0; m < 4; ++m)
@@ -458,8 +487,34 @@
           }
         });
       __syncthreads();
+    } else if (t < ngm) {
+      int tm, tn; tile_rc(t - nq - nkv, 8, tm, tn);
+      gemm_tile<2, 4>(p.pb(), 256, p.WpT(), 256, 256, tm * 256, tn * 256, smem,
+        [&](f32x4 (&acc)[4][4], int row0, int col0, int fr, int fq) {
+#pragma unroll
+          for (int m = 0; m < 4; ++m)
+#pragma unroll
+            for (int n = 0; n < 4; ++n)
+#pragma unroll
+              for (int j = 0; j < 4; ++j)
+                p.projb()[(size_t)(row0 + m * 16 + fq * 4 + j) * D_ + col0 + n * 16 + fr] = f2bf(acc[m][n][j]);
+        });
+    } else if (t >= ngm + 16) {
+      const int r0 = (t - ngm - 16) * 256, tid = TID();
+#pragma unroll 1
+      for (int it = 0; it < 16; ++it) {
+        const int pr = it * NT + tid, row = r0 + (pr >> 5), i = pr & 31, b = row >> 12, s = row & 4095;
+        const float x1 = p.krsum()[(size_t)row * 64 + i], x2 = p.krsum()[(size_t)row * 64 + 32 + i];
+        const float2 cs = p.cs()[(size_t)row * 32 + i];
+        const u16 o1 = f2bf(x1 * cs.x - x2 * cs.y), o2 = f2bf(x1 * cs.y + x2 * cs.x);
+#pragma unroll
+        for (int hh = 0; hh < 8; ++hh) {
+          u16* kd = p.Km() + ((size_t)(b * 8 + hh) * S_ + s) * 192 + 128;
+          kd[i] = o1; kd[32 + i] = o2;
+        }
+      }
     } else {
-      const int seq = t - nq - nkv;
+      const int seq = t - ngm;
       if ((TID() >> 6) == 0) {
         const int lane = TID() & 63;
         const float* src = p.logf() + (size_t)seq * S_ + lane * 64;
@@ -533,7 +588,7 @@
 template <int TYPE>
 __device__ __forceinline__ void attn_item(const Params& p, char* smem, int bh, int qb) {
   constexpr int DQK = TYPE ? 128 : 192, NKS = DQK / 16, KSTR = DQK * 2 + 16, VSTR = 128;
-  constexpr int KCH = DQK / 8, NKL = 64 * KCH / 256;
+  constexpr int KCH = DQK / 8, NKL = 64 * KCH / NT;
   constexpr float C2 = (TYPE ? 0.08838834764831845f : 0.07216878364870322f) * 1.4426950408889634f;
   char* sK = smem; char* sV = smem + 25600; float* sF = (float*)(smem + 25600 + 32768);
   const int tid = TID(), lane = tid & 63, wid = tid >> 6, c = lane & 31, hi = lane >> 5;
@@ -541,7 +596,7 @@
   const u16* Kb = (TYPE ? p.Kf() : p.Km()) + (size_t)bh * S_ * DQK;
   const u16* Vb = (TYPE ? p.VfT() : p.VmT()) + (size_t)bh * 128 * S_;
   const float* Fb = p.Fk() + (size_t)bh * S_;
-  const int qrow = qb * 128 + wid * 32;
+  const int qrow = qb * 256 + wid * 32;
   bf16x8 qf[NKS];
 #pragma unroll
   for (int ks = 0; ks < NKS; ++ks) qf[ks] = *(const bf16x8*)(Qb + (size_t)(qrow + c) * DQK + ks * 16 + hi * 8);
@@ -551,14 +606,14 @@
 #pragma unroll
     for (int r = 0; r < 16; ++r) o[db][r] = 0.f;
   float m = -1e30f, l = 0.f;
-  const int ntiles = 2 * qb + 2;
+  const int ntiles = 4 * qb + 4;
   u32x4 kreg[NKL];
   float4 freg = make_float4(0.f, 0.f, 0.f, 0.f);
   const unsigned koff = (unsigned)tid * 16u;
   auto load_k = [&](int kt) {
     const char* kb = (const char*)(Kb + (size_t)kt * 64 * DQK);
 #pragma unroll
-    for (int i = 0; i < NKL; ++i) kreg[i] = *(const u32x4*)(kb + i * 4096 + koff);
+    for (int i = 0; i < NKL; ++i) kreg[i] = *(const u32x4*)(kb + i * 8192 + koff);
     if (TYPE) { if (tid < 16) freg = *(const float4*)(Fb + kt * 64 + tid * 4); }
   };
   const unsigned voff = (unsigned)((((tid >> 3) * S_) + (((tid & 7) ^ ((tid >> 4) & 7)) * 8)) * 2);
@@ -566,12 +621,12 @@
     const char* vb = (const char*)(Vb + kt * 64);
     char* dst = sV + (kt & 1) * 16384 + tid * 16;
 #pragma unroll
-    for (int i = 0; i < 4; ++i)
-      __builtin_amdgcn_global_load_lds((const unsigned*)(vb + (size_t)i * 32 * S_ * 2 + voff), (unsigned*)(dst + i * 4096), 16, 0, 0);
+    for (int i = 0; i < 2; ++i)
+      __builtin_amdgcn_global_load_lds((const unsigned*)(vb + (size_t)i * 64 * S_ * 2 + voff), (unsigned*)(dst + i * 8192), 16, 0, 0);
   };
   auto store_tile = [&]() {
 #pragma unroll
-    for (int i = 0; i < NKL; ++i) { const int ch = tid + 256 * i, key = ch / KCH, dc = ch % KCH; *(u32x4*)(sK + key * KSTR + dc * 16) = kreg[i]; }
+    for (int i = 0; i < NKL; ++i) { const int ch = tid + NT * i, key = ch / KCH, dc = ch % KCH; *(u32x4*)(sK + key * KSTR + dc * 16) = kreg[i]; }
     if (TYPE) { if (tid < 16) { const float L2E = 1.4426950408889634f; *(float4*)(sF + tid * 4) = make_float4(freg.x * L2E, freg.y * L2E, freg.z * L2E, freg.w * L2E); } }
   };
   const int krow = (c & 19) | ((c & 4) << 1) | ((c & 8) >> 1);
@@ -689,8 +744,8 @@
     if (TID() == 0) *sItem = (int)atomicAdd(q, 1u);
     __syncthreads();
     const int item = *sItem;
-    if (item >= 128) break;
-    const int qb = 31 - (item >> 2), r = item & 3, type = r >> 1, bh = x + 8 * (r & 1);
+    if (item >= 64) break;
+    const int qb = 15 - (item >> 2), r = item & 3, type = r >> 1, bh = x + 8 * (r & 1);
     if (type == 0) attn_item<0>(p, smem, bh, qb); else attn_item<1>(p, smem, bh, qb);
   }
   unsigned* qc = p.ctr() + 48;
@@ -705,10 +760,10 @@
 }
 
 __device__ void phase_outproj(const Params& p, char* smem, int bid, int nb) {
-  const int ntiles = 64 * 16;
+  const int ntiles = 32 * 8;
   for (int t = vblock(bid, nb); t < ntiles; t += nb) {
-    int tm, tn; tile_rc(t, 16, tm, tn);
-    gemm128(p.omix(), D_, p.WoutT(), D_, D_, tm * 128, tn * 128, smem,
+    int tm, tn; tile_rc(t, 8, tm, tn);
+    gemm_tile<2, 4>(p.omix(), D_, p.WoutT(), D_, D_, tm * 256, tn * 256, smem,
       [&](f32x4 (&acc)[4][4], int row0, int col0, int fr, int fq) {
 #pragma unroll
         for (int m = 0; m < 4; ++m)
@@ -725,7 +780,7 @@
 
 __device__ void phase_ln1(const Params& p, int bid, int nb) {
   const int lane = TID() & 63, wid = TID() >> 6;
-  for (int t = bid * 4 + wid; t < T_; t += nb * 4) {
+  for (int t = bid * 8 + wid; t < T_; t += nb * 8) {
     float* row = p.y1() + (size_t)t * D_;
     float4 v[8];
     float sum = 0.f;
@@ -783,8 +838,8 @@
   {
     float* ks = (float*)smem;
 #pragma unroll
-    for (int i = 0; i < 16; ++i) {
-      const int idx = (i * 256 + tid) * 4;
+    for (int i = 0; i < 8; ++i) {
+      const int idx = (i * NT + tid) * 4;
       const float* src = (idx < 8192 ? p.keys1 : p.keys2) + (size_t)h * 8192 + (idx & 8191);
       *(float4*)(ks + idx) = *(const float4*)src;
     }
@@ -810,21 +865,21 @@
   __syncthreads();
   unsigned* L = (unsigned*)smem;
 #pragma unroll
-  for (int r = 0; r < 16; ++r) L[(wc * 16 + r) * 128 + wr * 64 + lane] = t[r];
+  for (int r = 0; r < 16; ++r) L[(wc * 16 + r) * 256 + wr * 64 + lane] = t[r];
   __syncthreads();
-  if (wid < 2) {
+  if (wid < 4) {
     const int tok = wid * 64 + lane;
     unsigned ck[16]; int ce[16];
 #pragma unroll
     for (int i = 0; i < 16; ++i) { ck[i] = 0u; ce[i] = 0; }
 #pragma unroll 1
     for (int a = 0; a < 16; ++a) {
-      const unsigned ka = L[a * 128 + tok];
+      const unsigned ka = L[a * 256 + tok];
       const int i1a = (127 - (int)(ka & 127u)) * 128; const float v1a = unordkey(ka & ~127u);
       const int nbm1 = (int)((0x1112347FULL >> (4 * a)) & 15ULL);
 #pragma unroll 1
       for (int b = 0; b <= nbm1; ++b) {
-        const unsigned kb = L[(16 + b) * 128 + tok];
+        const unsigned kb = L[(16 + b) * 256 + tok];
         const int i2b = 127 - (int)(kb & 127u); const float v2b = unordkey(kb & ~127u);
         ins16p(ck, ce, ordkey(v1a + v2b), i1a + i2b);
       }
@@ -834,7 +889,7 @@
 #pragma unroll
     for (int r = 0; r < 16; ++r) { ex[r] = __expf(unordkey(ck[r]) - mx); sum += ex[r]; }
     const float inv = 1.f / sum;
-    const size_t o = ((size_t)(tm * 128 + tok) * 8 + h) * 16;
+    const size_t o = ((size_t)(tm * 256 + tok) * 8 + h) * 16;
     int* ed = p.eidxG() + o; float* gd = p.gateG() + o;
 #pragma unroll
     for (int r = 0; r < 16; r += 4) {
@@ -845,35 +900,32 @@
 }
 
 __device__ void phase_mid(const Params& p, char* smem, int bid, int nb) {
-  const int ng = 64 * 16, nq = 64 * 8;
+  const int ng = 32 * 8, nq = 32 * 8;
   for (int t = vblock(bid, nb); t < ng + nq; t += nb) {
     if (t < ng) {
-      int tm, tn; tile_rc(t, 16, tm, tn);
-      f32x4 pacc[4][4], acc[4][4];
-      gemm_core(p.pb(), 256, p.WpT(), 256, 256, tm * 128, tn * 128, smem, pacc);
-      gemm_core(p.h1b(), D_, p.WgT(), D_, D_, tm * 128, tn * 128, smem, acc);
-      {
-        const int tid = TID(), wid = tid >> 6, lane = tid & 63, wr = wid >> 1, wc = wid & 1, fr = lane & 15, fq = lane >> 4;
-        const size_t base = (size_t)(tm * 128 + wr * 64 + fq * 4) * D_ + tn * 128 + wc * 64 + fr;
-        const float* yb = p.y1() + base;
-        float* ob = p.out + base;
-#pragma unroll
-        for (int m = 0; m < 4; ++m) {
-#pragma unroll
-          for (int n = 0; n < 4; ++n)
-#pragma unroll
-            for (int j = 0; j < 4; ++j) {
-              const int o = (m * 16 + j) * D_ + n * 16;
-              const float sg = 1.f / (1.f + __expf(-acc[m][n][j]));
-              ob[o] = ALPHA * yb[o] + pacc[m][n][j] * sg;
-            }
-        }
-      }
+      int tm, tn; tile_rc(t, 8, tm, tn);
+      gemm_tile<2, 4>(p.h1b(), D_, p.WgT(), D_, D_, tm * 256, tn * 256, smem,
+        [&](f32x4 (&acc)[4][4], int row0, int col0, int fr, int fq) {
+          const size_t base = (size_t)(row0 + fq * 4) * D_ + col0 + fr;
+          const float* yb = p.y1() + base;
+          const u16* pj = p.projb() + base;
+          float* ob = p.out + base;
+#pragma unroll
+          for (int m = 0; m < 4; ++m)
+#pragma unroll
+            for (int n = 0; n < 4; ++n)
+#pragma unroll
+              for (int j = 0; j < 4; ++j) {
+                const int o = (m * 16 + j) * D_ + n * 16;
+                const float sg = 1.f / (1.f + __expf(-acc[m][n][j]));
+                ob[o] = ALPHA * yb[o] + bf2f(pj[o]) * sg;
+              }
+        });
     } else {
       int tm, tn; tile_rc(t - ng, 8, tm, tn);
-      f32x4 acc[4][4];
-      gemm_core(p.h1b(), D_, p.WpqT(), D_, D_, tm * 128, tn * 128, smem, acc);
-      route_tile(p, smem, acc, tm, tn);
+      f32x4 acc[1][4][4];
+      gemm_core<4, 2>(p.h1b(), D_, p.WpqT(), D_, D_, tm * 256, tn * 128, smem, acc);
+      route_tile(p, smem, acc[0], tm, tn);
     }
   }
 }
@@ -907,12 +959,12 @@
   float* qs = (float*)smem;
   float* sc = (float*)(smem + 8192);
   int* eidx = (int*)(smem + 24576);
-  float* gts = (float*)(smem + 32768);
-  for (int it = bid; it < T_ / 16; it += nb) {
-    const int t0 = it * 16;
+  float* gts = (float*)(smem + 40960);
+  for (int it = bid; it < T_ / 32; it += nb) {
+    const int t0 = it * 32;
 #pragma unroll
     for (int i = 0; i < 2; ++i) {
-      const int idx = (i * 256 + tid) * 4;
+      const int idx = (i * NT + tid) * 4;
       *(int4*)(eidx + idx) = *(const int4*)(p.eidxG() + (size_t)t0 * 128 + idx);
       *(float4*)(gts + idx) = *(const float4*)(p.gateG() + (size_t)t0 * 128 + idx);
     }
@@ -1021,7 +1073,7 @@
 }
 
 template <int PH>
-__global__ void __launch_bounds__(256, 2) phase_kernel(Params p) {
+__global__ void __launch_bounds__(NT, 2) phase_kernel(Params p) {
   __shared__ __attribute__((aligned(16))) char smem[SMEM_BYTES];
   run_phase<PH>(p, smem, blockIdx.x, gridDim.x);
 }
@@ -1079,7 +1131,7 @@
 typedef const __attribute__((address_space(4))) unsigned long long* kargp_t;
 static_assert(sizeof(Params) % 8 == 0, "Params must be a pack of 8-byte fields");
 #define RUN_PHASE(N) run_phase<N>(p_, smem, bid, nb);
-__global__ void __launch_bounds__(256, 2) fwd_kernel(Params p_) {
+__global__ void __launch_bounds__(NT, 2) fwd_kernel(Params p_) {
   __shared__ __attribute__((aligned(16))) char smem[SMEM_BYTES + 64];
   const int bid = blockIdx.x, nb = gridDim.x;
   unsigned* bar = (unsigned*)(p_.ws + O_CTR);
@@ -1117,27 +1169,27 @@
     (void)hipGetDevice(&dev);
     (void)hipDeviceGetAttribute(&cus, hipDeviceAttributeMultiprocessorCount, dev);
 #if SINGLE_LAUNCH
-    (void)hipOccupancyMaxActiveBlocksPerMultiprocessor(&per_cu, fwd_kernel, 256, 0);
+    (void)hipOccupancyMaxActiveBlocksPerMultiprocessor(&per_cu, fwd_kernel, NT, 0);
 #else
     per_cu = 2;
 #endif
-    if (per_cu > 2) per_cu = 2;
+    if (per_cu > 1) per_cu = 1;
     if (per_cu < 1) per_cu = 1;
     grid_blocks = cus * per_cu;
   }
 #if SINGLE_LAUNCH
   (void)hipMemsetAsync(d_ws, 0, 16384, stream);
   void* args[] = {&p};
-  hipError_t e = hipLaunchCooperativeKernel((void*)fwd_kernel, dim3(grid_blocks), dim3(256), args, 0, stream);
+  hipError_t e = hipLaunchCooperativeKernel((void*)fwd_kernel, dim3(grid_blocks), dim3(NT), args, 0, stream);
   if (e != hipSuccess) fprintf(stderr, "cooperative launch failed: %s (grid %d)\n", hipGetErrorString(e), grid_blocks);
 #else
-  phase_kernel<0><<<grid_blocks, 256, 0, stream>>>(p);
-  phase_kernel<1><<<grid_blocks, 256, 0, stream>>>(p);
-  phase_kernel<2><<<grid_blocks, 256, 0, stream>>>(p);
-  phase_kernel<3><<<grid_blocks, 256, 0, stream>>>(p);
-  phase_kernel<4><<<grid_blocks, 256, 0, stream>>>(p);
-  phase_kernel<5><<<grid_blocks, 256, 0, stream>>>(p);
-  phase_kernel<6><<<grid_blocks, 256, 0, stream>>>(p);
-  phase_kernel<7><<<grid_blocks, 256, 0, stream>>>(p);
+  phase_kernel<0><<<grid_blocks, NT, 0, stream>>>(p);
+  phase_kernel<1><<<grid_blocks, NT, 0, stream>>>(p);
+  phase_kernel<2><<<grid_blocks, NT, 0, stream>>>(p);
+  phase_kernel<3><<<grid_blocks, NT, 0, stream>>>(p);
+  phase_kernel<4><<<grid_blocks, NT, 0, stream>>>(p);
+  phase_kernel<5><<<grid_blocks, NT, 0, stream>>>(p);
+  phase_kernel<6><<<grid_blocks, NT, 0, stream>>>(p);
+  phase_kernel<7><<<grid_blocks, NT, 0, stream>>>(p);
 #endif
 }
```

New measurement: 1.666 ms. 1.04x faster.
